# Kernel tuning notes

Hardware: AMD Instinct MI355X
Metric: run time of the kernel (lower is better)

## Reference

```python
"""One inference step (prompt group + sample group) of a hybrid decoder trunk.

Each layer is one conditioned, gated, parallel-branch mixer sub-layer with DeepNorm post-normalisation:
  shift, scale, gate = split(c @ w_cond + b_cond)            (adaLN conditioning, per sequence)
  h   = x * (1 + scale) + shift                               (x is the post-normalised residual stream)
  [lru_x | lru_z | ssd_z | ssd_xBC | ssd_dt | merge_logits] = h @ w_in   (ONE combined input projection)
  branch A (Hawk/Griffin RG-LRU): conv4(lru_x) -> RG-LRU -> * silu(lru_z) -> @ w_lru_proj
  branch B (Mamba-2 SSD):         silu(conv4(ssd_xBC)) -> chunked SSD (+D skip) -> gated RMSNorm with silu(ssd_z) -> @ w_ssd_proj
  m   = sigmoid(g_A) * A + sigmoid(g_B) * B                   (per-channel learned merge gates)
  x  <- LayerNorm(alpha * x + gate * (m @ w_out)),  alpha = (2*DEPTH)^(1/4)

Inputs:
  x_prompt (BATCH, SEQ, D_MODEL), x_sample (DEC_BATCH, DEC_SEQ, D_MODEL)
  state_lru_h    (DEPTH, DEC_BATCH, D_LRU)
  state_lru_conv (DEPTH, DEC_BATCH, CONV_W-1, D_LRU)
  state_ssd_h    (DEPTH, DEC_BATCH, SSD_HEADS, SSD_HEAD_DIM, SSD_STATE)
  state_ssd_conv (DEPTH, DEC_BATCH, CONV_W-1, SSD_CONV_DIM)
  c_prompt (BATCH, D_MODEL), c_sample (DEC_BATCH, D_MODEL), then weights (leading DEPTH axis).
Output tuple:
  (y_prompt (BATCH, SEQ, D_MODEL), y_sample (DEC_BATCH, DEC_SEQ, D_MODEL),
   lru_h_prompt (DEPTH, BATCH, D_LRU), lru_conv_prompt (DEPTH, BATCH, CONV_W-1, D_LRU),
   ssd_h_prompt (DEPTH, BATCH, SSD_HEADS, SSD_HEAD_DIM, SSD_STATE), ssd_conv_prompt (DEPTH, BATCH, CONV_W-1, SSD_CONV_DIM),
   lru_h_sample (DEPTH, DEC_BATCH, D_LRU), lru_conv_sample (DEPTH, DEC_BATCH, CONV_W-1, D_LRU),
   ssd_h_sample (DEPTH, DEC_BATCH, SSD_HEADS, SSD_HEAD_DIM, SSD_STATE), ssd_conv_sample (DEPTH, DEC_BATCH, CONV_W-1, SSD_CONV_DIM))
"""
import math
import jax
import jax.numpy as jnp
from jax import lax

D_MODEL = 1024
BATCH = 8
SEQ = 2048
DEPTH = 1
DEC_BATCH = 128
DEC_SEQ = 1

D_LRU = D_MODEL
LRU_BLOCKS = 16
LRU_BLOCK_W = D_LRU // LRU_BLOCKS
LRU_C = 8.0
SSD_EXPAND = 2
D_SSD = SSD_EXPAND * D_MODEL
SSD_HEAD_DIM = 64
SSD_HEADS = D_SSD // SSD_HEAD_DIM
SSD_GROUPS = 4
SSD_HPG = SSD_HEADS // SSD_GROUPS
SSD_STATE = 128
SSD_CHUNK = 128
SSD_CONV_DIM = D_SSD + 2 * SSD_GROUPS * SSD_STATE
CONV_W = 4
N_IN = 2 * D_LRU + D_SSD + SSD_CONV_DIM + SSD_HEADS + 2 * D_MODEL
LN_EPS = 1e-5
RMS_EPS = 1e-5
DEEPNORM_ALPHA = (2.0 * DEPTH) ** 0.25
DEEPNORM_BETA = (8.0 * DEPTH) ** -0.25


def _layer_norm(x, g, b):
    xf = x.astype(jnp.float32)
    mu = jnp.mean(xf, -1, keepdims=True)
    var = jnp.mean(jnp.square(xf - mu), -1, keepdims=True)
    return ((xf - mu) * lax.rsqrt(var + LN_EPS) * g + b).astype(x.dtype)


def _causal_conv(u, buf, w, b):
    T = u.shape[1]
    up = jnp.concatenate([buf.astype(u.dtype), u], axis=1)
    out = b + w[0] * up[:, 0:T]
    for k in range(1, CONV_W):
        out = out + w[k] * up[:, k:k + T]
    return out, up[:, -(CONV_W - 1):]


def _linear_scan(a, b, h0):
    b = b.at[:, 0].add(a[:, 0] * h0)
    def comb(l, r):
        return (l[0] * r[0], r[0] * l[1] + r[1])
    _, h = lax.associative_scan(comb, (a, b), axis=1)
    return h


def _rg_lru(u, h0, wa, ba, wx, bx, lam, seq_start):
    Bn, T, _ = u.shape
    uf = u.astype(jnp.float32)
    ub = uf.reshape(Bn, T, LRU_BLOCKS, LRU_BLOCK_W)
    r = jax.nn.sigmoid(jnp.einsum('btnk,nkj->btnj', ub, wa).reshape(Bn, T, D_LRU) + ba)
    i = jax.nn.sigmoid(jnp.einsum('btnk,nkj->btnj', ub, wx).reshape(Bn, T, D_LRU) + bx)
    log_a = -LRU_C * r * jax.nn.softplus(-lam.astype(jnp.float32))
    a = jnp.exp(log_a)
    mult = jnp.sqrt(-jnp.expm1(2.0 * log_a))
    if seq_start:
        mult = mult.at[:, 0].set(1.0)
    h = _linear_scan(a, mult * i * uf, h0.astype(jnp.float32))
    return h, h[:, -1]


def _ssd(xh, dt, A, Bm, Cm, h0):
    Bn, T = xh.shape[0], xh.shape[1]
    L = min(SSD_CHUNK, T)
    nc = -(-T // L)
    pad = nc * L - T
    if pad:
        pw = lambda t: jnp.pad(t, [(0, 0), (0, pad)] + [(0, 0)] * (t.ndim - 2))
        xh, dt, Bm, Cm = pw(xh), pw(dt), pw(Bm), pw(Cm)
    xs = (xh.astype(jnp.float32) * dt[..., None]).reshape(Bn, nc, L, SSD_GROUPS, SSD_HPG, SSD_HEAD_DIM)
    a = (dt * A).reshape(Bn, nc, L, SSD_GROUPS, SSD_HPG)
    acs = jnp.transpose(jnp.cumsum(a, axis=2), (0, 1, 3, 4, 2))
    Bc = Bm.astype(jnp.float32).reshape(Bn, nc, L, SSD_GROUPS, SSD_STATE)
    Cc = Cm.astype(jnp.float32).reshape(Bn, nc, L, SSD_GROUPS, SSD_STATE)
    mask = jnp.tril(jnp.ones((L, L), dtype=bool))
    seg = acs[..., :, None] - acs[..., None, :]
    decay = jnp.exp(jnp.where(mask, seg, -jnp.inf))
    cb = jnp.einsum('bclgn,bcsgn->bcgls', Cc, Bc)
    y_diag = jnp.einsum('bcgls,bcghls,bcsghp->bclghp', cb, decay, xs)
    decay_end = jnp.exp(acs[..., -1:] - acs)
    states = jnp.einsum('bclgn,bcghl,bclghp->bcghpn', Bc, decay_end, xs)
    chunk_decay = jnp.exp(acs[..., -1])
    h0g = h0.astype(jnp.float32).reshape(Bn, SSD_GROUPS, SSD_HPG, SSD_HEAD_DIM, SSD_STATE)
    def step(h, inp):
        dec, s = inp
        return dec[..., None, None] * h + s, h
    h_last, h_in = lax.scan(step, h0g, (jnp.moveaxis(chunk_decay, 1, 0), jnp.moveaxis(states, 1, 0)))
    h_in = jnp.moveaxis(h_in, 0, 1)
    y_off = jnp.einsum('bclgn,bcghpn,bcghl->bclghp', Cc, h_in, jnp.exp(acs))
    y = (y_diag + y_off).reshape(Bn, nc * L, SSD_HEADS, SSD_HEAD_DIM)[:, :T]
    return y, h_last.reshape(Bn, SSD_HEADS, SSD_HEAD_DIM, SSD_STATE)


def _gated_rmsnorm(y, z, w):
    g = y.astype(jnp.float32) * jax.nn.silu(z.astype(jnp.float32))
    sh = g.shape
    gg = g.reshape(sh[:-1] + (SSD_GROUPS, D_SSD // SSD_GROUPS))
    gg = gg * lax.rsqrt(jnp.mean(gg * gg, -1, keepdims=True) + RMS_EPS)
    return gg.reshape(sh) * w


def _layer(x, c, lru_h0, lru_buf, ssd_h0, ssd_buf, seq_start,
           w_cond, b_cond, w_in, lru_conv_w, lru_conv_b, lru_wa, lru_ba, lru_wx, lru_bx, lru_lambda,
           ssd_conv_w, ssd_conv_b, ssd_dt_bias, ssd_a_log, ssd_d, ssd_norm_w,
           w_lru_proj, w_ssd_proj, w_out, ln_g, ln_b):
    Bn, T, _ = x.shape
    mod = c @ w_cond + b_cond
    shift, scale, gate = mod[:, :D_MODEL], mod[:, D_MODEL:2 * D_MODEL], mod[:, 2 * D_MODEL:]
    h = x * (1.0 + scale[:, None]) + shift[:, None]
    proj = h @ w_in
    o = 0
    lru_x = proj[..., o:o + D_LRU]; o += D_LRU
    lru_z = proj[..., o:o + D_LRU]; o += D_LRU
    ssd_z = proj[..., o:o + D_SSD]; o += D_SSD
    ssd_xbc = proj[..., o:o + SSD_CONV_DIM]; o += SSD_CONV_DIM
    ssd_dt = proj[..., o:o + SSD_HEADS]; o += SSD_HEADS
    merge_logits = proj[..., o:o + 2 * D_MODEL]
    u, lru_buf_new = _causal_conv(lru_x, lru_buf, lru_conv_w, lru_conv_b)
    hs, lru_h_new = _rg_lru(u, lru_h0, lru_wa, lru_ba, lru_wx, lru_bx, lru_lambda, seq_start)
    y_lru = hs * jax.nn.silu(lru_z.astype(jnp.float32))
    xbc, ssd_buf_new = _causal_conv(ssd_xbc, ssd_buf, ssd_conv_w, ssd_conv_b)
    xbc = jax.nn.silu(xbc)
    xs = xbc[..., :D_SSD].reshape(Bn, T, SSD_HEADS, SSD_HEAD_DIM)
    Bm = xbc[..., D_SSD:D_SSD + SSD_GROUPS * SSD_STATE].reshape(Bn, T, SSD_GROUPS, SSD_STATE)
    Cm = xbc[..., D_SSD + SSD_GROUPS * SSD_STATE:].reshape(Bn, T, SSD_GROUPS, SSD_STATE)
    dt = jax.nn.softplus((ssd_dt + ssd_dt_bias).astype(jnp.float32))
    A = -jnp.exp(ssd_a_log.astype(jnp.float32))
    y, ssd_h_new = _ssd(xs, dt, A, Bm, Cm, ssd_h0)
    y = y + ssd_d[:, None] * xs
    y_ssd = _gated_rmsnorm(y.reshape(Bn, T, D_SSD), ssd_z, ssd_norm_w)
    g = jax.nn.sigmoid(merge_logits.astype(jnp.float32))
    merged = g[..., :D_MODEL] * (y_lru @ w_lru_proj) + g[..., D_MODEL:] * (y_ssd @ w_ssd_proj)
    out = merged @ w_out
    x_new = _layer_norm(DEEPNORM_ALPHA * x + gate[:, None] * out, ln_g, ln_b).astype(x.dtype)
    return x_new, lru_h_new, lru_buf_new, ssd_h_new, ssd_buf_new


def setup_inputs(seed: int = 0) -> dict:
    key = jax.random.key(seed)
    ks = jax.random.split(key, 32)
    f32 = jnp.float32
    nrm = lambda k, shape, s: (jax.random.normal(k, shape, f32) * s)
    Dp = DEPTH
    a_c = jax.random.uniform(ks[20], (Dp, D_LRU), f32, 0.9, 0.999)
    s_l = a_c ** (1.0 / LRU_C)
    lru_lambda = jnp.log(s_l) - jnp.log1p(-s_l)
    dt0 = jnp.exp(jax.random.uniform(ks[21], (Dp, SSD_HEADS), f32, math.log(1e-3), math.log(1e-1)))
    ssd_dt_bias = dt0 + jnp.log(-jnp.expm1(-dt0))
    return {
        "x_prompt": nrm(ks[0], (BATCH, SEQ, D_MODEL), 1.0),
        "x_sample": nrm(ks[1], (DEC_BATCH, DEC_SEQ, D_MODEL), 1.0),
        "state_lru_h": nrm(ks[2], (Dp, DEC_BATCH, D_LRU), 0.5),
        "state_lru_conv": nrm(ks[3], (Dp, DEC_BATCH, CONV_W - 1, D_LRU), 1.0),
        "state_ssd_h": nrm(ks[4], (Dp, DEC_BATCH, SSD_HEADS, SSD_HEAD_DIM, SSD_STATE), 0.1),
        "state_ssd_conv": nrm(ks[5], (Dp, DEC_BATCH, CONV_W - 1, SSD_CONV_DIM), 1.0),
        "c_prompt": nrm(ks[6], (BATCH, D_MODEL), 1.0),
        "c_sample": nrm(ks[7], (DEC_BATCH, D_MODEL), 1.0),
        "w_cond": nrm(ks[8], (Dp, D_MODEL, 3 * D_MODEL), 0.2 * D_MODEL ** -0.5),
        "b_cond": nrm(ks[9], (Dp, 3 * D_MODEL), 0.02),
        "w_in": nrm(ks[10], (Dp, D_MODEL, N_IN), D_MODEL ** -0.5),
        "lru_conv_w": nrm(ks[11], (Dp, CONV_W, D_LRU), CONV_W ** -0.5),
        "lru_conv_b": nrm(ks[12], (Dp, D_LRU), 0.02),
        "lru_wa": nrm(ks[13], (Dp, LRU_BLOCKS, LRU_BLOCK_W, LRU_BLOCK_W), LRU_BLOCK_W ** -0.5),
        "lru_ba": nrm(ks[14], (Dp, D_LRU), 0.02),
        "lru_wx": nrm(ks[15], (Dp, LRU_BLOCKS, LRU_BLOCK_W, LRU_BLOCK_W), LRU_BLOCK_W ** -0.5),
        "lru_bx": nrm(ks[16], (Dp, D_LRU), 0.02),
        "lru_lambda": lru_lambda,
        "ssd_conv_w": nrm(ks[17], (Dp, CONV_W, SSD_CONV_DIM), CONV_W ** -0.5),
        "ssd_conv_b": nrm(ks[18], (Dp, SSD_CONV_DIM), 0.02),
        "ssd_dt_bias": ssd_dt_bias,
        "ssd_a_log": jnp.log(jax.random.uniform(ks[22], (Dp, SSD_HEADS), f32, 1.0, 16.0)),
        "ssd_d": 1.0 + nrm(ks[23], (Dp, SSD_HEADS), 0.1),
        "ssd_norm_w": 1.0 + nrm(ks[24], (Dp, D_SSD), 0.1),
        "w_lru_proj": nrm(ks[25], (Dp, D_LRU, D_MODEL), DEEPNORM_BETA * D_LRU ** -0.5),
        "w_ssd_proj": nrm(ks[26], (Dp, D_SSD, D_MODEL), DEEPNORM_BETA * D_SSD ** -0.5),
        "w_out": nrm(ks[27], (Dp, D_MODEL, D_MODEL), DEEPNORM_BETA * D_MODEL ** -0.5),
        "ln_g": 1.0 + nrm(ks[28], (Dp, D_MODEL), 0.1),
        "ln_b": nrm(ks[29], (Dp, D_MODEL), 0.02),
    }


def reference(x_prompt, x_sample, state_lru_h, state_lru_conv, state_ssd_h, state_ssd_conv,
              c_prompt, c_sample, w_cond, b_cond, w_in, lru_conv_w, lru_conv_b, lru_wa, lru_ba,
              lru_wx, lru_bx, lru_lambda, ssd_conv_w, ssd_conv_b, ssd_dt_bias, ssd_a_log, ssd_d,
              ssd_norm_w, w_lru_proj, w_ssd_proj, w_out, ln_g, ln_b):
    xp, xs = x_prompt, x_sample
    Bp = x_prompt.shape[0]
    dt_ = x_prompt.dtype
    p_lh, p_lc, p_sh, p_sc = [], [], [], []
    s_lh, s_lc, s_sh, s_sc = [], [], [], []
    for l in range(DEPTH):
        weights = (w_cond[l], b_cond[l], w_in[l], lru_conv_w[l], lru_conv_b[l], lru_wa[l], lru_ba[l],
                   lru_wx[l], lru_bx[l], lru_lambda[l], ssd_conv_w[l], ssd_conv_b[l], ssd_dt_bias[l],
                   ssd_a_log[l], ssd_d[l], ssd_norm_w[l], w_lru_proj[l], w_ssd_proj[l], w_out[l],
                   ln_g[l], ln_b[l])
        xp, a1, a2, a3, a4 = _layer(
            xp, c_prompt,
            jnp.zeros((Bp, D_LRU), jnp.float32),
            jnp.zeros((Bp, CONV_W - 1, D_LRU), dt_),
            jnp.zeros((Bp, SSD_HEADS, SSD_HEAD_DIM, SSD_STATE), jnp.float32),
            jnp.zeros((Bp, CONV_W - 1, SSD_CONV_DIM), dt_),
            True, *weights)
        p_lh.append(a1); p_lc.append(a2); p_sh.append(a3); p_sc.append(a4)
        xs, b1, b2, b3, b4 = _layer(
            xs, c_sample, state_lru_h[l], state_lru_conv[l], state_ssd_h[l], state_ssd_conv[l],
            False, *weights)
        s_lh.append(b1); s_lc.append(b2); s_sh.append(b3); s_sc.append(b4)
    return (xp, xs,
            jnp.stack(p_lh), jnp.stack(p_lc), jnp.stack(p_sh), jnp.stack(p_sc),
            jnp.stack(s_lh), jnp.stack(s_lc), jnp.stack(s_sh), jnp.stack(s_sc))
```

## Files before the change

kernel.hip:

```cpp
#include <hip/hip_runtime.h>
#include <cstdio>
#include <cstdint>
namespace pg8 {
#define PG8_LAS __attribute__((address_space(3)))
typedef unsigned short bf16_t;
typedef short bf16x8 __attribute__((ext_vector_type(8)));
typedef float f32x4 __attribute__((ext_vector_type(4)));
typedef unsigned u32x4 __attribute__((ext_vector_type(4)));
constexpr int BM = 256, BK = 64, HALF = 128, HTB = HALF * BK * 2  , STAGE_BYTES = 8 * HTB, NXCD = 8, WGM = 8;

__host__ __device__ __forceinline__ int lds_byte(int r, int c) { const int st = (r >> 4) * 2 + (c >> 5), rr = r & 15, cc = c & 31, ob = rr * 64 + cc * 2; return st * 1024 + (ob ^ (((ob >> 9) & 1) << 5)); }
__host__ __device__ __forceinline__ void stage_rc(int b, int& R, int& C) { const int st = b / 1024, sb = b % 1024, swz = sb ^ (((sb >> 9) & 1) << 5); R = (st >> 1) * 16 + swz / 64; C = (st & 1) * 32 + (swz % 64) / 2; }
__host__ __device__ __forceinline__ int perm32(int rho) { const int n = rho >> 4, i = rho & 15; return 8 * (i >> 2) + 4 * n + (i & 3); }

struct Unit { int pm, pn; };
struct Gemm { const bf16_t* A; const bf16_t* Bt; int M, N, K; };

struct StaticOrder {
    int nM, nN, nwg, G, c;
    __host__ __device__ void init(int M, int N, int G_, int c_) { nM = M / BM; nN = N / BM; nwg = nM * nN; G = G_; c = c_; }
    __host__ __device__ bool next(int i, Unit& u) const {
        const long L = (long)i * G + c; if (L >= nwg) return false;
        int wgid = (int)L; { const int q = nwg / NXCD, r = nwg % NXCD, xcd = wgid % NXCD, off = wgid / NXCD; wgid = (xcd < r ? xcd * (q + 1) : r * (q + 1) + (xcd - r) * q) + off; }
        const int nig = WGM * nN, gid = wgid / nig, fm = gid * WGM, gsz = (nM - fm) < WGM ? (nM - fm) : WGM;
        u.pm = fm + ((wgid % nig) % gsz); u.pn = (wgid % nig) / gsz; return true;
    }
    __device__ __forceinline__ void a_ready(const Unit&) const {}
    __device__ __forceinline__ void done(const Unit&) const {}
};
__device__ __forceinline__ unsigned cvt_pk_bf16(float lo, float hi) { unsigned r; asm volatile("v_cvt_pk_bf16_f32 %0, %1, %2" : "=v"(r) : "v"(lo), "v"(hi)); return r; }
template <class Epi, class Sched, bool ALIGN_EPI = false, bool SP2 = false>
__device__ __forceinline__ void gemm_phase(PG8_LAS unsigned char* lds, const Gemm g, const Sched& S, const Epi& E) {
    const int tid = threadIdx.x, wid = __builtin_amdgcn_readfirstlane(tid >> 6), lane = tid & 63, wr = wid >> 2, wc = wid & 3, fr = lane & 15, fq = lane >> 4;
    const int K = g.K, nt = K / BK;
    unsigned voffA[2], voffB[2];
#pragma unroll
    for (int i = 0; i < 2; ++i) { int R, C; stage_rc(tid * 16 + i * 8192, R, C); const int Rb = Epi::PERM ? ((R & ~31) + perm32(R & 31)) : R;
        voffA[i] = (unsigned)(R * K + C) * 2u; voffB[i] = (unsigned)(Rb * K + C) * 2u; }
    const size_t kstep = (size_t)(BK * 2);
    const size_t hstep = (size_t)HALF * K * 2;
    const size_t tstep = 2 * hstep;
    const unsigned ldsw = (unsigned)wid * 1024u;
    const int aoff = lds_byte(wr * 64 + fr, fq * 8), boff = lds_byte(wc * 32 + fr, fq * 8);
#define PG8_SA(b, h) (((b) * 2 + (h)) * HTB)
#define PG8_SB(b, h) ((4 + (b) * 2 + (h)) * HTB)
#define PG8_STAGE(bufoff, gbase, voff) do { _Pragma("unroll") for (int _i = 0; _i < 2; ++_i) \
        __builtin_amdgcn_global_load_lds((const unsigned*)((const char*)(gbase) + (voff)[_i]), (PG8_LAS unsigned*)(lds + (bufoff) + ldsw + _i * 8192), 16, 0, 0); } while (0)
#define PG8_LDA(dst, b, h) do { _Pragma("unroll") for (int m = 0; m < 4; ++m) _Pragma("unroll") for (int k = 0; k < 2; ++k) dst[m][k] = *(const PG8_LAS bf16x8*)(lds + PG8_SA(b, h) + aoff + m * 2048 + k * 1024); } while (0)
#define PG8_LDB(dst, b, h) do { _Pragma("unroll") for (int n = 0; n < 2; ++n) _Pragma("unroll") for (int k = 0; k < 2; ++k) dst[n][k] = *(const PG8_LAS bf16x8*)(lds + PG8_SB(b, h) + boff + n * 2048 + k * 1024); } while (0)
#define PG8_MMA(ai, bj, At, Bt) do { __builtin_amdgcn_s_setprio(1); _Pragma("unroll") for (int m = 0; m < 4; ++m) _Pragma("unroll") for (int n = 0; n < 2; ++n) _Pragma("unroll") for (int k = 0; k < 2; ++k) \
        acc[ai][bj][m][n] = __builtin_amdgcn_mfma_f32_16x16x32_bf16(Bt[n][k], At[m][k], acc[ai][bj][m][n], 0, 0, 0); __builtin_amdgcn_s_setprio(0); } while (0)
#define PG8_WAIT_V(n) asm volatile("s_waitcnt vmcnt(" #n ")" ::: "memory")
#define PG8_WAIT_L(n) asm volatile("s_waitcnt lgkmcnt(" #n ")" ::: "memory")
#define PG8_BAR __builtin_amdgcn_s_barrier()
#define PG8_SCHED __builtin_amdgcn_sched_barrier(0)
    Unit cur, nxt; int ui = 0;
    if (!S.next(0, cur)) return;
    f32x4 acc[2][2][4][2];
#pragma unroll
    for (int a = 0; a < 2; ++a)
#pragma unroll
        for (int b = 0; b < 2; ++b)
#pragma unroll
            for (int m = 0; m < 4; ++m)
#pragma unroll
                for (int n = 0; n < 2; ++n) acc[a][b][m][n] = (f32x4){0.f, 0.f, 0.f, 0.f};
    bf16x8 At[4][2], B0[2][2], B1[2][2];
    const char* cA = (const char*)g.A + (size_t)cur.pm * tstep; const char* cB = (const char*)g.Bt + (size_t)cur.pn * tstep;
    S.a_ready(cur);
    if constexpr (SP2) {
        PG8_STAGE(PG8_SB(0, 0), cB, voffB); PG8_STAGE(PG8_SB(0, 1), cB + hstep, voffB); PG8_STAGE(PG8_SA(0, 0), cA, voffA); PG8_STAGE(PG8_SA(0, 1), cA + hstep, voffA);
        if (wr == 1) PG8_BAR;
        PG8_WAIT_V(2); PG8_BAR;
        PG8_STAGE(PG8_SB(1, 0), cB + kstep, voffB); PG8_STAGE(PG8_SA(1, 0), cA + kstep, voffA); PG8_STAGE(PG8_SB(1, 1), cB + hstep + kstep, voffB);
        PG8_WAIT_V(6); PG8_BAR;
    } else {
        PG8_STAGE(PG8_SB(0, 0), cB, voffB); PG8_STAGE(PG8_SA(0, 0), cA, voffA); PG8_STAGE(PG8_SB(0, 1), cB + hstep, voffB); PG8_STAGE(PG8_SA(0, 1), cA + hstep, voffA);
        if (wr == 1) PG8_BAR;
        PG8_WAIT_V(4); PG8_BAR;
        PG8_STAGE(PG8_SB(1, 0), cB + kstep, voffB); PG8_STAGE(PG8_SA(1, 0), cA + kstep, voffA); PG8_STAGE(PG8_SB(1, 1), cB + hstep + kstep, voffB);
        PG8_WAIT_V(6); PG8_BAR;
    }
    for (;;) {
        const bool has_next = S.next(ui + 1, nxt);
        const char* nA = has_next ? (const char*)g.A + (size_t)nxt.pm * tstep : cA; const char* nB = has_next ? (const char*)g.Bt + (size_t)nxt.pn * tstep : cB;
        for (int t = 0; t < nt; t += 2) {
            const bool last = (t == nt - 2);
            const char* a1 = cA + (size_t)(t + 1) * kstep;
            const char* a2 = last ? nA : cA + (size_t)(t + 2) * kstep; const char* b2 = last ? nB : cB + (size_t)(t + 2) * kstep;
            const char* a3 = a2 + kstep; const char* b3 = b2 + kstep;
            if (last && has_next) S.a_ready(nxt);
            if constexpr (Epi::HOOK) { if (t >= 8 && t <= 32 && (t & 7) == 0) E.hook(acc, cur, t, wr, wc, fr, fq); }
            if constexpr (SP2) {
            PG8_LDB(B0, 0, 0); PG8_LDB(B1, 0, 1); PG8_SCHED; PG8_LDA(At, 0, 0); PG8_STAGE(PG8_SA(1, 1), a1 + hstep, voffA);
            PG8_WAIT_V(8); PG8_WAIT_L(0); PG8_BAR; PG8_MMA(0, 0, At, B0); PG8_MMA(0, 1, At, B1); PG8_BAR; PG8_SCHED;
            PG8_LDA(At, 0, 1); PG8_STAGE(PG8_SB(0, 0), b2, voffB); PG8_STAGE(PG8_SB(0, 1), b2 + hstep, voffB); PG8_STAGE(PG8_SA(0, 0), a2, voffA);
            PG8_WAIT_V(8); PG8_WAIT_L(0); PG8_BAR; PG8_MMA(1, 0, At, B0); PG8_MMA(1, 1, At, B1); PG8_BAR; PG8_SCHED;
            PG8_LDB(B0, 1, 0); PG8_LDB(B1, 1, 1); PG8_SCHED; PG8_LDA(At, 1, 0); PG8_STAGE(PG8_SA(0, 1), a2 + hstep, voffA);
            PG8_WAIT_V(8); PG8_WAIT_L(0); PG8_BAR; PG8_MMA(0, 0, At, B0); PG8_MMA(0, 1, At, B1); PG8_BAR; PG8_SCHED;
            PG8_LDA(At, 1, 1); PG8_STAGE(PG8_SB(1, 0), b3, voffB); PG8_STAGE(PG8_SB(1, 1), b3 + hstep, voffB); PG8_STAGE(PG8_SA(1, 0), a3, voffA);
            PG8_WAIT_V(8); PG8_WAIT_L(0); PG8_BAR; PG8_MMA(1, 0, At, B0); PG8_MMA(1, 1, At, B1); PG8_BAR; PG8_SCHED;
            } else {
            PG8_LDB(B0, 0, 0); PG8_SCHED; PG8_LDA(At, 0, 0); PG8_STAGE(PG8_SA(1, 1), a1 + hstep, voffA);
            PG8_WAIT_L(8); PG8_BAR; PG8_WAIT_L(0); PG8_MMA(0, 0, At, B0); PG8_BAR; PG8_SCHED;
            PG8_LDB(B1, 0, 1); PG8_STAGE(PG8_SB(0, 0), b2, voffB);
            PG8_BAR; PG8_WAIT_L(0); PG8_MMA(0, 1, At, B1); PG8_BAR;
            PG8_LDA(At, 0, 1); PG8_STAGE(PG8_SA(0, 0), a2, voffA);
            PG8_BAR; PG8_WAIT_L(0); PG8_MMA(1, 0, At, B0); PG8_BAR; PG8_SCHED;
            PG8_STAGE(PG8_SB(0, 1), b2 + hstep, voffB);
            PG8_WAIT_V(6); PG8_BAR; PG8_MMA(1, 1, At, B1); PG8_BAR;
            PG8_LDB(B0, 1, 0); PG8_SCHED; PG8_LDA(At, 1, 0); PG8_STAGE(PG8_SA(0, 1), a2 + hstep, voffA);
            PG8_WAIT_L(8); PG8_BAR; PG8_WAIT_L(0); PG8_MMA(0, 0, At, B0); PG8_BAR; PG8_SCHED;
            PG8_LDB(B1, 1, 1); PG8_STAGE(PG8_SB(1, 0), b3, voffB);
            PG8_BAR; PG8_WAIT_L(0); PG8_MMA(0, 1, At, B1); PG8_BAR;
            PG8_LDA(At, 1, 1); PG8_STAGE(PG8_SA(1, 0), a3, voffA);
            PG8_BAR; PG8_WAIT_L(0); PG8_MMA(1, 0, At, B0); PG8_BAR; PG8_SCHED;
            PG8_STAGE(PG8_SB(1, 1), b3 + hstep, voffB);
            PG8_WAIT_V(6); PG8_BAR; PG8_MMA(1, 1, At, B1); PG8_BAR;
            }
        }
        if constexpr (ALIGN_EPI) { if (wr == 0) PG8_BAR; }
        if constexpr (!Epi::AFTER_DRAIN) { E(acc, cur, wr, wc, fr, fq); S.done(cur); }
        if (!has_next) break;
#pragma unroll
        for (int a = 0; a < 2; ++a)
#pragma unroll
            for (int b = 0; b < 2; ++b)
#pragma unroll
                for (int m = 0; m < 4; ++m)
#pragma unroll
                    for (int n = 0; n < 2; ++n) acc[a][b][m][n] = (f32x4){0.f, 0.f, 0.f, 0.f};
        cur = nxt; cA = nA; cB = nB; ++ui;
        if constexpr (ALIGN_EPI) { if (wr == 1) PG8_BAR; }
    }
    PG8_WAIT_V(0);
    if constexpr (!ALIGN_EPI) { if (wr == 0) PG8_BAR; }
    PG8_BAR;
    if constexpr (Epi::AFTER_DRAIN) { E.fused(acc, cur, wr, wc, fr, fq, lds, wid, lane); S.done(cur); }
#undef PG8_SA
#undef PG8_SB
#undef PG8_STAGE
#undef PG8_LDA
#undef PG8_LDB
#undef PG8_MMA
#undef PG8_WAIT_V
#undef PG8_WAIT_L
#undef PG8_BAR
#undef PG8_SCHED
}
}

#ifndef MK_N_LAUNCHES
#define MK_N_LAUNCHES 1
#endif
constexpr int N_LAUNCHES = MK_N_LAUNCHES;
constexpr int N_PHASES = 7;
constexpr int D = 1024, TSEQ = 2048, NB_P = 8, NB_S = 128;
constexpr int MP = NB_P * TSEQ;
constexpr int MTOT = MP + NB_S;
constexpr int MPAD = 16640;
constexpr int NPAD = 9472;
constexpr int C_LX = 0, C_LZ = 1024, C_SZ = 2048, C_XBC = 4096, C_MG = 7168, C_DT = 9216;
constexpr int NHEAD = 32;
constexpr float LN_EPS = 1e-5f, RMS_EPS = 1e-5f;
constexpr float ALPHA = 1.189207115002721f;
constexpr size_t O_Y = 0, O_LHP = 16908288, O_LCP = 16916480, O_SHP = 16941056, O_SCP = 19038208,
                 O_LHS = 19111936, O_LCS = 19243008, O_SHS = 19636224, O_SCS = 53190656, O_END = 54370304;
constexpr size_t MiB = 1u << 20;
constexpr size_t WS_CTL = 0, CTL_ZERO_BYTES = 64 * 1024;
constexpr size_t WS_MOD = 1 * MiB, WS_GWT = 3 * MiB, WS_DT = 4 * MiB, WS_SSQ = 7 * MiB, WS_WOUT = 10 * MiB, WS_WSSD = 12 * MiB, WS_WLRU = 16 * MiB,
                 WS_WIN = 18 * MiB, WS_H = 37 * MiB, WS_YSSD = 70 * MiB, WS_YLRU = 136 * MiB, WS_PROJ = 169 * MiB, WS_TBUF = 470 * MiB, WS_END = 503 * MiB;
static_assert(WS_WIN + (size_t)NPAD * 1024 * 2 <= WS_H && WS_H + (size_t)MPAD * 1024 * 2 <= WS_YSSD && WS_YSSD + (size_t)MPAD * 2048 * 2 <= WS_YLRU && WS_YLRU + (size_t)MPAD * 1024 * 2 <= WS_PROJ
              && WS_PROJ + (size_t)MPAD * NPAD * 2 <= WS_TBUF && WS_TBUF + (size_t)MPAD * 1024 * 2 <= WS_END, "ws map");
constexpr int LDS_BYTES = 155648;
constexpr int MISC_OFF = 155648 - 256;

#define LAS __attribute__((address_space(3)))
typedef unsigned short bf16_t;
typedef float f32x4 __attribute__((ext_vector_type(4)));
typedef float f32x2 __attribute__((ext_vector_type(2)));
typedef short bf16x8 __attribute__((ext_vector_type(8)));
typedef unsigned u32x4 __attribute__((ext_vector_type(4)));
typedef unsigned u32x2 __attribute__((ext_vector_type(2)));

__device__ __forceinline__ unsigned pk2(float lo, float hi) { return pg8::cvt_pk_bf16(lo, hi); }
__device__ __forceinline__ float bflo(unsigned w) { return __uint_as_float(w << 16); }
__device__ __forceinline__ float bfhi(unsigned w) { return __uint_as_float(w & 0xffff0000u); }
__device__ __forceinline__ float bf1(bf16_t v) { return __uint_as_float(((unsigned)v) << 16); }
__device__ __forceinline__ float fexp(float x) { return __builtin_amdgcn_exp2f(x * 1.4426950408889634f); }
__device__ __forceinline__ float frcp(float x) { return __builtin_amdgcn_rcpf(x); }
__device__ __forceinline__ float sigm(float x) { return frcp(1.f + fexp(-x)); }
__device__ __forceinline__ float silu(float x) { return x * sigm(x); }
__device__ __forceinline__ float softplus_acc(float x) { return fmaxf(x, 0.f) + log1pf(expf(-fabsf(x))); }
__device__ __forceinline__ float neg_expm1(float x) {
    const float p = -x * (1.f + x * (0.5f + x * (0.16666667f + x * (0.041666668f + x * (0.0083333338f + x * 0.0013888889f)))));
    const float q = 1.f - fexp(x);
    return x > -0.3f ? p : q;
}
__device__ __forceinline__ float wave_sum(float v) {
#pragma unroll
    for (int o = 1; o < 64; o <<= 1) v += __shfl_xor(v, o);
    return v;
}
#define LDS_WAIT() asm volatile("s_waitcnt lgkmcnt(0)" ::: "memory")
#define VM_WAIT() asm volatile("s_waitcnt vmcnt(0)" ::: "memory")
#define CFENCE() asm volatile("" ::: "memory")
#define LAUNDER(v) asm volatile("" : "+v"(v))

#define XB_TMO      128
#define XB_XCNT(j)  (256  + 64 * (j))
#define XB_XSUB(j)  (1280 + 64 * (j))
#define XB_XGEN(j)  (2304 + 64 * (j))
#define XB_TOP      3328
#define XB_TOPGEN   3392
#define XCD_BAR_WORDS 3456
#define XB_SPIN_CAP (1u << 18)
__device__ __forceinline__ unsigned xb_ld(unsigned* p)              { return __hip_atomic_load(p, __ATOMIC_RELAXED, __HIP_MEMORY_SCOPE_AGENT); }
__device__ __forceinline__ unsigned xb_add(unsigned* p, unsigned v) { return __hip_atomic_fetch_add(p, v, __ATOMIC_RELAXED, __HIP_MEMORY_SCOPE_AGENT); }
__device__ __forceinline__ unsigned xb_xcc_id() { return (unsigned)__builtin_amdgcn_s_getreg((3 << 11) | 20) & 0xFu; }
#define XB_SPIN(cond, bar) do { unsigned _sp = 0; while (cond) { __builtin_amdgcn_s_sleep(1); \
    if ((++_sp & 255u) == 0u) { if (xb_ld(&(bar)[XB_TMO])) break; if (_sp > XB_SPIN_CAP) { atomicAdd(&(bar)[XB_TMO], 1u); break; } } } } while (0)
struct XcdBarrier { unsigned* bar; unsigned x; volatile LAS unsigned* st; };
__device__ __forceinline__ XcdBarrier xcd_barrier_post(unsigned* bar, volatile LAS unsigned* st) {
    XcdBarrier b; b.bar = bar; b.x = xb_xcc_id(); b.st = st;
    if (threadIdx.x == 0) (void)xb_add(&bar[XB_XCNT(b.x)], 1u);
    return b;
}
__device__ __forceinline__ void xcd_barrier_complete(unsigned* bar, unsigned x, unsigned& nloc, unsigned& nx) {
    const unsigned G = gridDim.x * gridDim.y * gridDim.z;
    unsigned sum, cnt, mine, sp = 0u;
    for (;;) {
        sum = 0u; cnt = 0u; mine = 0u;
#pragma unroll
        for (unsigned j = 0; j < 16; ++j) { const unsigned c = xb_ld(&bar[XB_XCNT(j)]); sum += c; cnt += (c > 0u) ? 1u : 0u; mine = (j == x) ? c : mine; }
        if (sum == G) break;
        __builtin_amdgcn_s_sleep(1);
        if ((++sp & 255u) == 0u) { if (xb_ld(&bar[XB_TMO])) break; if (sp > XB_SPIN_CAP) { atomicAdd(&bar[XB_TMO], 1u); break; } }
    }
    nloc = mine > 0u ? mine : 1u; nx = cnt > 0u ? cnt : 1u;
}
__device__ __forceinline__ void xcd_barrier(const XcdBarrier& b) {
    asm volatile("s_waitcnt vmcnt(0)" ::: "memory");
    __syncthreads();
    if (threadIdx.x == 0) {
        unsigned* bar = b.bar;
        __builtin_amdgcn_s_waitcnt(0);
        unsigned nloc = b.st[0], nx = b.st[1];
        if (nloc == 0u) { xcd_barrier_complete(bar, b.x, nloc, nx); b.st[0] = nloc; b.st[1] = nx; }
        const unsigned old = xb_add(&bar[XB_XSUB(b.x)], 1u);
        const unsigned gen = old / nloc;
        if (old + 1u == (gen + 1u) * nloc) {
            __builtin_amdgcn_fence(__ATOMIC_RELEASE, "agent");
            asm volatile("s_waitcnt vmcnt(0)" ::: "memory");
            const unsigned og = xb_add(&bar[XB_TOP], 1u);
            const unsigned tg = og / nx;
            if (og + 1u == (tg + 1u) * nx) xb_add(&bar[XB_TOPGEN], 1u);
            else XB_SPIN(xb_ld(&bar[XB_TOPGEN]) == tg, bar);
            __builtin_amdgcn_fence(__ATOMIC_ACQUIRE, "agent");
            xb_add(&bar[XB_XGEN(b.x)], 1u);
            asm volatile("s_waitcnt vmcnt(0)" ::: "memory");
        } else {
            XB_SPIN(xb_ld(&bar[XB_XGEN(b.x)]) == gen, bar);
            __builtin_amdgcn_fence(__ATOMIC_ACQUIRE, "agent");
            asm volatile("s_waitcnt vmcnt(0)" ::: "memory");
        }
    }
    __syncthreads();
}

struct Args { const float* in[29]; float* out; unsigned char* ws; int ph_lo, ph_hi; };
enum { I_XP = 0, I_XS, I_SLH, I_SLC, I_SSH, I_SSC, I_CP, I_CS, I_WCOND, I_BCOND, I_WIN, I_LCW, I_LCB, I_LWA, I_LBA, I_LWX, I_LBX, I_LAM,
       I_SCW, I_SCB, I_DTB, I_ALOG, I_SD, I_NORMW, I_WLRU, I_WSSD, I_WOUT, I_LNG, I_LNB };

__device__ __forceinline__ void transpose_item(const float* W, int ldw, int k0, int n0, bf16_t* WT, int ldt, int drow0, int dcol0, const float* kscale, LAS float* scr, int lane) {
#pragma unroll 8
    for (int i = 0; i < 32; ++i) { const int kk = 2 * i + (lane >> 5); float v = W[(size_t)(k0 + kk) * ldw + n0 + (lane & 31)]; if (kscale) v *= kscale[k0 + kk]; scr[kk * 33 + (lane & 31)] = v; }
    LDS_WAIT();
    const int c = lane & 7;
#pragma unroll
    for (int j = 0; j < 4; ++j) { const int n = (lane >> 3) + 8 * j; const LAS float* s = scr + (8 * c) * 33 + n;
        u32x4 o; o.x = pk2(s[0 * 33], s[1 * 33]); o.y = pk2(s[2 * 33], s[3 * 33]); o.z = pk2(s[4 * 33], s[5 * 33]); o.w = pk2(s[6 * 33], s[7 * 33]);
        *(u32x4*)(WT + (size_t)(drow0 + n) * ldt + dcol0 + 8 * c) = o; }
    LDS_WAIT();
}

__device__ __forceinline__ void p0_mod(const Args& a, LAS unsigned char* lds, int blk) {
    const int tid = threadIdx.x, lane = tid & 63, wid = __builtin_amdgcn_readfirstlane(tid >> 6), fr = lane & 15, fq = lane >> 4;
    const float* wc = a.in[I_WCOND]; const int n0 = blk * 16;
    float* MOD = (float*)(a.ws + WS_MOD);
    f32x4 acc[9];
#pragma unroll
    for (int i = 0; i < 9; ++i) acc[i] = (f32x4){0.f, 0.f, 0.f, 0.f};
    for (int ks = 0; ks < 4; ++ks) {
        const int k0 = (wid * 4 + ks) * 32 + 8 * fq;
        float bv[8];
#pragma unroll
        for (int j = 0; j < 8; ++j) bv[j] = wc[(size_t)(k0 + j) * 3072 + n0 + fr];
        union { bf16x8 v; unsigned u[4]; } bfr;
#pragma unroll
        for (int j = 0; j < 4; ++j) bfr.u[j] = pk2(bv[2 * j], bv[2 * j + 1]);
#pragma unroll
        for (int rt = 0; rt < 9; ++rt) {
            int row = 16 * rt + fr; row = row > 135 ? 135 : row;
            const float* src = row < 8 ? a.in[I_CP] + (size_t)row * 1024 : a.in[I_CS] + (size_t)(row - 8) * 1024;
            const f32x4 lo = *(const f32x4*)(src + k0), hi = *(const f32x4*)(src + k0 + 4);
            union { bf16x8 v; unsigned u[4]; } afr;
            afr.u[0] = pk2(lo[0], lo[1]); afr.u[1] = pk2(lo[2], lo[3]); afr.u[2] = pk2(hi[0], hi[1]); afr.u[3] = pk2(hi[2], hi[3]);
            acc[rt] = __builtin_amdgcn_mfma_f32_16x16x32_bf16(afr.v, bfr.v, acc[rt], 0, 0, 0);
        }
    }
    LAS float* red = (LAS float*)lds;
#pragma unroll
    for (int rt = 0; rt < 9; ++rt) *(LAS f32x4*)(red + ((wid * 9 + rt) * 64 + lane) * 4) = acc[rt];
    __syncthreads();
    for (int idx = tid; idx < 9 * 256; idx += 512) {
        const int rt = idx >> 8, rem = idx & 255, ln = rem >> 2, r = rem & 3;
        float s = 0.f;
#pragma unroll
        for (int w = 0; w < 8; ++w) s += red[((w * 9 + rt) * 64 + ln) * 4 + r];
        const int row = 16 * rt + 4 * (ln >> 4) + r, n = n0 + (ln & 15);
        if (row < 136) MOD[(size_t)row * 3072 + n] = s + a.in[I_BCOND][n];
    }
    __syncthreads();
}

__device__ __forceinline__ void p0_prep(const Args& a, LAS unsigned char* lds) {
    const int tid = threadIdx.x, lane = tid & 63, wid = __builtin_amdgcn_readfirstlane(tid >> 6);
    const int G = gridDim.x;
    for (int blk = blockIdx.x; blk < 192; blk += G) p0_mod(a, lds, blk);
    LAS float* scr = (LAS float*)(lds + wid * 16384);
    bf16_t* WIN = (bf16_t*)(a.ws + WS_WIN); bf16_t* WSSD = (bf16_t*)(a.ws + WS_WSSD); bf16_t* WLRU = (bf16_t*)(a.ws + WS_WLRU); bf16_t* WOUT = (bf16_t*)(a.ws + WS_WOUT); bf16_t* GWT = (bf16_t*)(a.ws + WS_GWT);
    const int gw = blockIdx.x * 8 + wid, NGW = G * 8;
    constexpr int I_A = 16 * 289, I_B = 32 * 32, I_C = 16 * 32, I_D = 16 * 32, I_E = 64;
    for (int it = gw; it < I_A + I_B + I_C + I_D + I_E; it += NGW) {
        int r = it;
        if (r < I_A) { const int kb = r / 289, nb = r % 289, n0 = 32 * nb; const int drow = n0 < 7168 ? n0 : (n0 < 7200 ? C_DT : n0 - 32);
            transpose_item(a.in[I_WIN], 9248, 64 * kb, n0, WIN, 1024, drow, 64 * kb, nullptr, scr, lane); continue; } r -= I_A;
        if (r < I_B) { const int kb = r / 32, nb = r % 32; transpose_item(a.in[I_WSSD], 1024, 64 * kb, 32 * nb, WSSD, 2048, 32 * nb, 64 * kb, a.in[I_NORMW], scr, lane); continue; } r -= I_B;
        if (r < I_C) { const int kb = r / 32, nb = r % 32; transpose_item(a.in[I_WLRU], 1024, 64 * kb, 32 * nb, WLRU, 1024, 32 * nb, 64 * kb, nullptr, scr, lane); continue; } r -= I_C;
        if (r < I_D) { const int kb = r / 32, nb = r % 32; transpose_item(a.in[I_WOUT], 1024, 64 * kb, 32 * nb, WOUT, 1024, 32 * nb, 64 * kb, nullptr, scr, lane); continue; } r -= I_D;
        { const int gate = r >> 5, m = (r >> 1) & 15, nb = r & 1;
            transpose_item(a.in[gate ? I_LWX : I_LWA] + (size_t)m * 4096, 64, 0, 32 * nb, GWT + (size_t)m * 8192, 64, gate * 64 + 32 * nb, 0, nullptr, scr, lane); }
    }
}

__device__ __forceinline__ void p1_modulate(const Args& a) {
    const int tid = threadIdx.x, lane = tid & 63, wid = __builtin_amdgcn_readfirstlane(tid >> 6);
    const int gw = blockIdx.x * 8 + wid, NGW = gridDim.x * 8;
    const float* MOD = (const float*)(a.ws + WS_MOD); bf16_t* H = (bf16_t*)(a.ws + WS_H);
    for (int row = gw; row < MTOT; row += NGW) {
        const int bi = row < MP ? (row >> 11) : (8 + row - MP);
        const float* x = row < MP ? a.in[I_XP] + (size_t)row * D : a.in[I_XS] + (size_t)(row - MP) * D;
        const float* md = MOD + (size_t)bi * 3072;
#pragma unroll
        for (int j = 0; j < 4; ++j) { const int c = 4 * lane + 256 * j;
            const f32x4 xv = *(const f32x4*)(x + c), sh = *(const f32x4*)(md + c), sc = *(const f32x4*)(md + 1024 + c);
            const f32x4 v = xv * (sc + 1.0f) + sh;
            u32x2 o; o.x = pk2(v[0], v[1]); o.y = pk2(v[2], v[3]);
            *(u32x2*)(H + (size_t)row * D + c) = o; }
    }
}

struct EpiProj {
    static constexpr bool PERM = true, AFTER_DRAIN = false, HOOK = false;
    bf16_t* O; float* DT;
    __device__ __forceinline__ void hook(pg8::f32x4 (&)[2][2][4][2], const pg8::Unit&, int, int, int, int, int) const {}
    __device__ __forceinline__ void operator()(const pg8::f32x4 (&acc)[2][2][4][2], const pg8::Unit& u, int wr, int wc, int fr, int fq) const {
        const int row0 = u.pm * 256 + wr * 64 + fr, col0 = u.pn * 256 + wc * 32 + 8 * fq;
#pragma unroll
        for (int ai = 0; ai < 2; ++ai)
#pragma unroll
            for (int m = 0; m < 4; ++m) { const int row = row0 + ai * 128 + m * 16; bf16_t* rowp = O + (size_t)row * NPAD + col0;
#pragma unroll
                for (int bj = 0; bj < 2; ++bj) { const pg8::f32x4 v0 = acc[ai][bj][m][0], v1 = acc[ai][bj][m][1];
                    u32x4 w; w.x = pk2(v0[0], v0[1]); w.y = pk2(v0[2], v0[3]); w.z = pk2(v1[0], v1[1]); w.w = pk2(v1[2], v1[3]);
                    *(u32x4*)(rowp + bj * 128) = w; }
                if (u.pn == 36 && wc == 0) { float* dp = DT + (size_t)row * 32 + 8 * fq; *(f32x4*)dp = acc[ai][0][m][0]; *(f32x4*)(dp + 4) = acc[ai][0][m][1]; } }
    }
};

__device__ __forceinline__ void mul4_inplace(pg8::f32x4& v, float f) {
    float x0 = v[0], x1 = v[1], x2 = v[2], x3 = v[3];
    asm("v_mul_f32_e32 %0, %1, %0" : "+v"(x0) : "v"(f)); asm("v_mul_f32_e32 %0, %1, %0" : "+v"(x1) : "v"(f));
    asm("v_mul_f32_e32 %0, %1, %0" : "+v"(x2) : "v"(f)); asm("v_mul_f32_e32 %0, %1, %0" : "+v"(x3) : "v"(f));
    v[0] = x0; v[1] = x1; v[2] = x2; v[3] = x3;
}
struct EpiLruT {
    static constexpr bool PERM = true, AFTER_DRAIN = false, HOOK = false;
    bf16_t* T; const bf16_t* PROJ;
    __device__ __forceinline__ void hook(pg8::f32x4 (&)[2][2][4][2], const pg8::Unit&, int, int, int, int, int) const {}
    __device__ __forceinline__ void operator()(const pg8::f32x4 (&acc)[2][2][4][2], const pg8::Unit& u, int wr, int wc, int fr, int fq) const {
        const int row0 = u.pm * 256 + wr * 64 + fr, col0 = u.pn * 256 + wc * 32 + 8 * fq;
#pragma unroll
        for (int ai = 0; ai < 2; ++ai)
#pragma unroll
            for (int m = 0; m < 4; ++m) { const int row = row0 + ai * 128 + m * 16;
#pragma unroll
                for (int bj = 0; bj < 2; ++bj) { const u32x4 la = *(const u32x4*)(PROJ + (size_t)row * NPAD + C_MG + col0 + bj * 128);
                    const pg8::f32x4 v0 = acc[ai][bj][m][0], v1 = acc[ai][bj][m][1];
                    u32x4 w; w.x = pk2(v0[0] * sigm(bflo(la[0])), v0[1] * sigm(bfhi(la[0]))); w.y = pk2(v0[2] * sigm(bflo(la[1])), v0[3] * sigm(bfhi(la[1])));
                    w.z = pk2(v1[0] * sigm(bflo(la[2])), v1[1] * sigm(bfhi(la[2]))); w.w = pk2(v1[2] * sigm(bflo(la[3])), v1[3] * sigm(bfhi(la[3])));
                    *(u32x4*)(T + (size_t)row * D + col0 + bj * 128) = w; CFENCE(); } }
    }
};
struct EpiMerge {
#ifndef HOOK_ON
#define HOOK_ON true
#endif
    static constexpr bool PERM = true, AFTER_DRAIN = false, HOOK = HOOK_ON;
    bf16_t* O; const bf16_t* T; const bf16_t* PROJ; const float* SSQ;
    __device__ __forceinline__ float ms(const float* p) const { const f32x4 a = *(const f32x4*)p, b = *(const f32x4*)(p + 4); return ((a[0] + a[1]) + (a[2] + a[3]) + (b[0] + b[1]) + (b[2] + b[3])) * (1.0f / 512.0f) + RMS_EPS; }
    __device__ __forceinline__ void hook(pg8::f32x4 (&acc)[2][2][4][2], const pg8::Unit& u, int t, int wr, int wc, int fr, int fq) const {
        if (t > 24) return;
        LAUNDER(fr);
        const int row0 = u.pm * 256 + wr * 64 + fr;
        const int g = (t >> 3) - 1;
#pragma unroll
        for (int ai = 0; ai < 2; ++ai)
#pragma unroll
            for (int m = 0; m < 4; ++m) { const int row = row0 + ai * 128 + m * 16; const float* sp = SSQ + (size_t)row * 32 + 8 * g;
                const float f = sqrtf(ms(sp + 8) * frcp(ms(sp)));
#pragma unroll
                for (int bj = 0; bj < 2; ++bj)
#pragma unroll
                    for (int n = 0; n < 2; ++n) mul4_inplace(acc[ai][bj][m][n], f);
                CFENCE(); }
    }
    __device__ __forceinline__ void operator()(const pg8::f32x4 (&acc)[2][2][4][2], const pg8::Unit& u, int wr, int wc, int fr, int fq) const {
        const int row0 = u.pm * 256 + wr * 64 + fr, col0 = u.pn * 256 + wc * 32 + 8 * fq;
#pragma unroll
        for (int ai = 0; ai < 2; ++ai)
#pragma unroll
            for (int m = 0; m < 4; ++m) { const int row = row0 + ai * 128 + m * 16; const float rs3 = __builtin_amdgcn_rsqf(ms(SSQ + (size_t)row * 32 + 24));
#pragma unroll
                for (int bj = 0; bj < 2; ++bj) { const u32x4 lb = *(const u32x4*)(PROJ + (size_t)row * NPAD + C_MG + 1024 + col0 + bj * 128);
                    const u32x4 tv = *(const u32x4*)(T + (size_t)row * D + col0 + bj * 128);
                    const pg8::f32x4 v0 = acc[ai][bj][m][0] * rs3, v1 = acc[ai][bj][m][1] * rs3;
                    u32x4 w; w.x = pk2(bflo(tv[0]) + v0[0] * sigm(bflo(lb[0])), bfhi(tv[0]) + v0[1] * sigm(bfhi(lb[0]))); w.y = pk2(bflo(tv[1]) + v0[2] * sigm(bflo(lb[1])), bfhi(tv[1]) + v0[3] * sigm(bfhi(lb[1])));
                    w.z = pk2(bflo(tv[2]) + v1[0] * sigm(bflo(lb[2])), bfhi(tv[2]) + v1[1] * sigm(bfhi(lb[2]))); w.w = pk2(bflo(tv[3]) + v1[2] * sigm(bflo(lb[3])), bfhi(tv[3]) + v1[3] * sigm(bfhi(lb[3])));
                    *(u32x4*)(O + (size_t)row * D + col0 + bj * 128) = w; CFENCE(); } }
    }
};

struct EpiOut {
    static constexpr bool PERM = false, AFTER_DRAIN = false, HOOK = false;
    float* out; const float* xp; const float* xs; const float* MOD;
    __device__ __forceinline__ void hook(pg8::f32x4 (&)[2][2][4][2], const pg8::Unit&, int, int, int, int, int) const {}
    __device__ __forceinline__ void operator()(const pg8::f32x4 (&acc)[2][2][4][2], const pg8::Unit& u, int wr, int wc, int fr, int fq) const {
        const int row0 = u.pm * 256 + wr * 64 + fr, col0 = u.pn * 256 + wc * 32 + 4 * fq;
#pragma unroll
        for (int ai = 0; ai < 2; ++ai)
#pragma unroll
            for (int m = 0; m < 4; ++m) { const int row = row0 + ai * 128 + m * 16;
                if (row < MTOT) {
                    const int bi = row < MP ? (row >> 11) : (8 + row - MP);
                    const float* x = row < MP ? xp + (size_t)row * D : xs + (size_t)(row - MP) * D;
                    const float* gt = MOD + (size_t)bi * 3072 + 2048;
#pragma unroll
                    for (int bj = 0; bj < 2; ++bj)
#pragma unroll
                        for (int n = 0; n < 2; ++n) { const int c = col0 + bj * 128 + n * 16;
                            const f32x4 xv = *(const f32x4*)(x + c), gv = *(const f32x4*)(gt + c);
                            *(f32x4*)(out + (size_t)row * D + c) = xv * ALPHA + gv * acc[ai][bj][m][n]; } } }
    }
};

__device__ __forceinline__ bf16x8 ldfrag(const LAS unsigned char* base, int stride, int row0, int k0, int fr, int fq) {
    return *(const LAS bf16x8*)(base + (row0 + fr) * stride + (k0 + 8 * fq) * 2);
}
__device__ __forceinline__ float bfx(const u32x4& v, int e) { return (e & 1) ? bfhi(v[e >> 1]) : bflo(v[e >> 1]); }
__device__ __forceinline__ float bfx2(const u32x2& v, int e) { return (e & 1) ? bfhi(v[e >> 1]) : bflo(v[e >> 1]); }

template <class T> __device__ __forceinline__ T ldg(const void* ubase, size_t uoff, unsigned voff) { return *(const T*)((const char*)ubase + uoff + (size_t)voff); }
template <class T> __device__ __forceinline__ void stg(void* ubase, size_t uoff, unsigned voff, T v) { *(T*)((char*)ubase + uoff + (size_t)voff) = v; }

__device__ __forceinline__ void ssd_prompt_item(const Args& a, LAS unsigned char* lds, int b, int h) {
    const int wid = __builtin_amdgcn_readfirstlane(threadIdx.x >> 6);
    const int g = h >> 3;
    constexpr int RS = 272, MATB = 128 * RS, HALFB = 64 * RS;
    constexpr int O_CC = 0, O_BC = MATB, O_BCT = 2 * MATB, O_XST = 3 * MATB, O_HB = 3 * MATB + HALFB, O_TAB = 3 * MATB + 2 * HALFB;
    LAS float* tab = (LAS float*)(lds + O_TAB) + wid * 256;
    const bf16_t* PROJ = (const bf16_t*)(a.ws + WS_PROJ); const float* DT = (const float*)(a.ws + WS_DT);
    bf16_t* YSSD = (bf16_t*)(a.ws + WS_YSSD); float* SSQ = (float*)(a.ws + WS_SSQ);
    const float A_h = -expf(a.in[I_ALOG][h]), D_h = a.in[I_SD][h], dtb = a.in[I_DTB][h];
    const float* cw = a.in[I_SCW]; const float* cb = a.in[I_SCB];
    const int l0 = 16 * wid;
    f32x4 sacc[4];
#pragma unroll
    for (int i = 0; i < 4; ++i) sacc[i] = (f32x4){0.f, 0.f, 0.f, 0.f};

    for (int c = 0; c < 16; ++c) {
        const size_t R0 = (size_t)b * TSEQ + 128 * c;
        float acs_last;
        {
            int t_ = threadIdx.x; LAUNDER(t_); const int lane = t_ & 63;
            const unsigned voD = (unsigned)(lane * 32 + h) * 4u;
            float dt0 = ldg<float>(DT, R0 * 128, voD), dt1 = ldg<float>(DT, (R0 + 64) * 128, voD);
            dt0 = softplus_acc(dt0 + dtb); dt1 = softplus_acc(dt1 + dtb);
            float s0 = dt0 * A_h, s1 = dt1 * A_h;
#pragma unroll
            for (int o = 1; o < 64; o <<= 1) { const float t0 = __shfl_up(s0, o), t1 = __shfl_up(s1, o); if (lane >= o) { s0 += t0; s1 += t1; } }
            s1 += __shfl(s0, 63);
            acs_last = __shfl(s1, 63);
            tab[lane] = s0; tab[64 + lane] = s1; tab[128 + lane] = dt0; tab[192 + lane] = dt1;
            LDS_WAIT(); CFENCE();
        }
        {
            int t_ = threadIdx.x; LAUNDER(t_);
            const int mat = t_ >> 8, tg = (t_ & 255) >> 4, oc = t_ & 15;
            const int chBC = 2048 + mat * 512 + g * 128 + 8 * oc;
            const unsigned voBC = (unsigned)((8 * tg) * NPAD + C_XBC + chBC) * 2u;
            u32x4 rawBC[11];
#pragma unroll
            for (int i = 0; i < 11; ++i) { const int tok = 8 * tg - 3 + i;
                if (c == 0 && tok < 0) rawBC[i] = (u32x4){0u, 0u, 0u, 0u};
                else rawBC[i] = ldg<u32x4>(PROJ, (R0 + i - 3) * (size_t)(NPAD * 2), voBC); }
            LAS unsigned char* rowp = lds + (mat ? O_CC : O_BC) + (8 * tg) * RS + 16 * oc;
            LAS unsigned char* colp = lds + O_BCT + (8 * oc) * RS + 16 * tg;
            LAS float* tabp = tab + 8 * tg;
#pragma unroll
            for (int hc = 0; hc < 2; ++hc) {
                f32x4 w[4], bv;
#pragma unroll
                for (int k = 0; k < 4; ++k) w[k] = ldg<f32x4>(cw, (size_t)(k * 3072 + 4 * hc) * 4, (unsigned)chBC * 4u);
                bv = ldg<f32x4>(cb, (size_t)(4 * hc) * 4, (unsigned)chBC * 4u);
                float oprev[4]; unsigned colpk[4][4];
#pragma unroll
                for (int j = 0; j < 8; ++j) {
                    float o[4];
#pragma unroll
                    for (int e = 0; e < 4; ++e) {
                        const int ee = 4 * hc + e;
                        float v = bv[e] + w[0][e] * bfx(rawBC[j], ee) + w[1][e] * bfx(rawBC[j + 1], ee) + w[2][e] * bfx(rawBC[j + 2], ee) + w[3][e] * bfx(rawBC[j + 3], ee);
                        o[e] = silu(v); }
                    u32x2 rp; rp.x = pk2(o[0], o[1]); rp.y = pk2(o[2], o[3]);
                    *(LAS u32x2*)(rowp + j * RS + 8 * hc) = rp;
                    if (mat == 0) {
                        const float de = fexp(acs_last - tabp[j]);
#pragma unroll
                        for (int e = 0; e < 4; ++e) { const float sv = o[e] * de; if (j & 1) colpk[e][j >> 1] = pk2(oprev[e], sv); else oprev[e] = sv; }
                    }
                }
                if (mat == 0) {
#pragma unroll
                    for (int e = 0; e < 4; ++e) { u32x4 cp; cp.x = colpk[e][0]; cp.y = colpk[e][1]; cp.z = colpk[e][2]; cp.w = colpk[e][3];
                        *(LAS u32x4*)(colp + (4 * hc + e) * RS) = cp; }
                }
                CFENCE();
            }
        }
        {
            int t_ = threadIdx.x; LAUNDER(t_);
            const int tg4 = t_ >> 4, qc = t_ & 15;
            const int chX = h * 64 + 4 * qc;
            const unsigned voX = (unsigned)((4 * tg4) * NPAD + C_XBC + chX) * 2u;
            u32x2 rawX[7];
#pragma unroll
            for (int i = 0; i < 7; ++i) { const int tok = 4 * tg4 - 3 + i;
                if (c == 0 && tok < 0) rawX[i] = (u32x2){0u, 0u};
                else rawX[i] = ldg<u32x2>(PROJ, (R0 + i - 3) * (size_t)(NPAD * 2), voX); }
            f32x4 w[4], bv;
#pragma unroll
            for (int k = 0; k < 4; ++k) w[k] = ldg<f32x4>(cw, (size_t)(k * 3072) * 4, (unsigned)chX * 4u);
            bv = ldg<f32x4>(cb, 0, (unsigned)chX * 4u);
            const f32x4 dt4 = *(const LAS f32x4*)(tab + 128 + 4 * tg4);
            float o[4][4];
#pragma unroll
            for (int j = 0; j < 4; ++j)
#pragma unroll
                for (int e = 0; e < 4; ++e) {
                    float v = bv[e] + w[0][e] * bfx2(rawX[j], e) + w[1][e] * bfx2(rawX[j + 1], e) + w[2][e] * bfx2(rawX[j + 2], e) + w[3][e] * bfx2(rawX[j + 3], e);
                    o[j][e] = silu(v) * dt4[j]; }
            LAS unsigned char* xp = lds + O_XST + (4 * qc) * RS + 8 * tg4;
#pragma unroll
            for (int e = 0; e < 4; ++e) { u32x2 cp; cp.x = pk2(o[0][e], o[1][e]); cp.y = pk2(o[2][e], o[3][e]);
                *(LAS u32x2*)(xp + e * RS) = cp; }
        }
        __syncthreads();
        f32x4 yacc[4], cbv[8];
        {
            int t_ = threadIdx.x; LAUNDER(t_); const int lane = t_ & 63, fr = lane & 15, fq = lane >> 4;
            const LAS unsigned char* fb = lds + fr * RS + 16 * fq;
            bf16x8 cf[4];
#pragma unroll
            for (int k = 0; k < 4; ++k) cf[k] = *(const LAS bf16x8*)(fb + O_CC + l0 * RS + 64 * k);
#pragma unroll
            for (int i = 0; i < 4; ++i) yacc[i] = (f32x4){0.f, 0.f, 0.f, 0.f};
            if (c > 0) {
#pragma unroll
                for (int pt = 0; pt < 4; ++pt)
#pragma unroll
                    for (int k = 0; k < 4; ++k) yacc[pt] = __builtin_amdgcn_mfma_f32_16x16x32_bf16(*(const LAS bf16x8*)(fb + O_HB + 16 * pt * RS + 64 * k), cf[k], yacc[pt], 0, 0, 0);
                const float ea = fexp(tab[l0 + fr]);
#pragma unroll
                for (int pt = 0; pt < 4; ++pt) yacc[pt] *= ea;
            }
#pragma unroll
            for (int st = 0; st < 8; ++st) { cbv[st] = (f32x4){0.f, 0.f, 0.f, 0.f};
#pragma unroll
                for (int k = 0; k < 4; ++k) cbv[st] = __builtin_amdgcn_mfma_f32_16x16x32_bf16(*(const LAS bf16x8*)(fb + O_BC + 16 * st * RS + 64 * k), cf[k], cbv[st], 0, 0, 0); }
            const float dec = fexp(acs_last);
#pragma unroll
            for (int pt = 0; pt < 4; ++pt) sacc[pt] *= dec;
#pragma unroll
            for (int k = 0; k < 4; ++k) { const bf16x8 bt = *(const LAS bf16x8*)(fb + O_BCT + l0 * RS + 64 * k);
#pragma unroll
                for (int pt = 0; pt < 4; ++pt) sacc[pt] = __builtin_amdgcn_mfma_f32_16x16x32_bf16(bt, *(const LAS bf16x8*)(fb + O_XST + 16 * pt * RS + 64 * k), sacc[pt], 0, 0, 0); }
        }
        __syncthreads();
        {
            int t_ = threadIdx.x; LAUNDER(t_); const int lane = t_ & 63, fr = lane & 15, fq = lane >> 4;
            const int l = l0 + fr; const float acs_l = tab[l], dl = D_h * frcp(tab[128 + l]);
            LAS unsigned char* mrow = lds + O_BC + l * RS + 8 * fq;
#pragma unroll
            for (int st = 0; st < 8; ++st) { const f32x4 as = *(const LAS f32x4*)(tab + 16 * st + 4 * fq);
                float m[4];
#pragma unroll
                for (int r = 0; r < 4; ++r) { const int sidx = 16 * st + 4 * fq + r; float v = cbv[st][r] * fexp(acs_l - as[r]); v = (sidx <= l) ? v : 0.f; m[r] = (sidx == l) ? v + dl : v; }
                u32x2 mp; mp.x = pk2(m[0], m[1]); mp.y = pk2(m[2], m[3]);
                *(LAS u32x2*)(mrow + 32 * st) = mp; }
            LDS_WAIT(); CFENCE();
            const LAS unsigned char* fb = lds + fr * RS + 16 * fq;
            const int kmax = wid >> 1;
            for (int k = 0; k <= kmax; ++k) { const bf16x8 mf = *(const LAS bf16x8*)(fb + O_BC + l0 * RS + 64 * k);
#pragma unroll
                for (int pt = 0; pt < 4; ++pt) yacc[pt] = __builtin_amdgcn_mfma_f32_16x16x32_bf16(*(const LAS bf16x8*)(fb + O_XST + 16 * pt * RS + 64 * k), mf, yacc[pt], 0, 0, 0); }
            const unsigned voZ = (unsigned)(fr * NPAD + C_SZ + h * 64 + 4 * fq) * 2u;
            const unsigned voY = (unsigned)(fr * 2048 + h * 64 + 4 * fq) * 2u, voS = (unsigned)(fr * 32 + h) * 4u;
            float ss = 0.f;
#pragma unroll
            for (int pt = 0; pt < 4; ++pt) {
                const u32x2 zr = ldg<u32x2>(PROJ, (R0 + l0) * (size_t)(NPAD * 2) + 32 * pt, voZ);
                const float g0 = yacc[pt][0] * silu(bflo(zr[0])), g1 = yacc[pt][1] * silu(bfhi(zr[0])), g2 = yacc[pt][2] * silu(bflo(zr[1])), g3 = yacc[pt][3] * silu(bfhi(zr[1]));
                ss += (g0 * g0 + g1 * g1) + (g2 * g2 + g3 * g3);
                u32x2 o; o.x = pk2(g0, g1); o.y = pk2(g2, g3);
                stg<u32x2>(YSSD, (R0 + l0) * (size_t)(2048 * 2) + 32 * pt, voY, o); }
            ss += __shfl_xor(ss, 16); ss += __shfl_xor(ss, 32);
            if (fq == 0) stg<float>(SSQ, (R0 + l0) * 128, voS, ss);
        }
        __syncthreads();
        if (c < 15) {
            int t_ = threadIdx.x; LAUNDER(t_); const int lane = t_ & 63, fr = lane & 15, fq = lane >> 4;
            LAS unsigned char* hp = lds + O_HB + fr * RS + (l0 + 4 * fq) * 2;
#pragma unroll
            for (int pt = 0; pt < 4; ++pt) { u32x2 o; o.x = pk2(sacc[pt][0], sacc[pt][1]); o.y = pk2(sacc[pt][2], sacc[pt][3]);
                *(LAS u32x2*)(hp + 16 * pt * RS) = o; }
        }
    }
    {
        const int lane = threadIdx.x & 63, fr = lane & 15, fq = lane >> 4;
        float* so = a.out + O_SHP + ((size_t)(b * NHEAD + h) * 64) * 128;
#pragma unroll
        for (int pt = 0; pt < 4; ++pt) *(f32x4*)(so + (size_t)(16 * pt + fr) * 128 + l0 + 4 * fq) = sacc[pt];
    }
    __syncthreads();
}

__device__ __forceinline__ void lru_prompt_item(const Args& a, LAS unsigned char* lds, int b, int nb, int half) {
    const int tid = threadIdx.x, lane = tid & 63, wid = __builtin_amdgcn_readfirstlane(tid >> 6), fr = lane & 15, fq = lane >> 4;
    constexpr int US = 144;
    LAS unsigned char* ub = lds;
    LAS unsigned char* gwl = lds + 18432;
    LAS unsigned char* uf = lds + 27648;
    LAS float* tot = (LAS float*)(lds + 46080);
    const bf16_t* PROJ = (const bf16_t*)(a.ws + WS_PROJ); bf16_t* YLRU = (bf16_t*)(a.ws + WS_YLRU);
    const bf16_t* GWT = (const bf16_t*)(a.ws + WS_GWT) + (size_t)nb * 8192;
    { const int r = tid >> 3, ck = tid & 7; const int srow = r < 32 ? half * 32 + r : 64 + half * 32 + (r - 32);
        *(LAS u32x4*)(gwl + r * US + 16 * ck) = *(const u32x4*)(GWT + (size_t)srow * 64 + 8 * ck); }
    const int tg = tid >> 4, qc = tid & 15;
    const int chq = nb * 64 + 4 * qc;
    f32x4 cwv[4], cbv;
#pragma unroll
    for (int k = 0; k < 4; ++k) cwv[k] = *(const f32x4*)(a.in[I_LCW] + k * 1024 + chq);
    cbv = *(const f32x4*)(a.in[I_LCB] + chq);
    float ba[2], bx[2], cl[2], carry[2];
#pragma unroll
    for (int ci = 0; ci < 2; ++ci) { const int ch = nb * 64 + half * 32 + 16 * ci + fr; ba[ci] = a.in[I_LBA][ch]; bx[ci] = a.in[I_LBX][ch]; cl[ci] = -8.0f * softplus_acc(-a.in[I_LAM][ch]); carry[ci] = 0.f; }
    const int t0w = 16 * wid;
    for (int c = 0; c < 16; ++c) {
        const size_t R0 = (size_t)b * TSEQ + 128 * c;
        u32x2 raw[7];
#pragma unroll
        for (int i = 0; i < 7; ++i) { const int tok = 4 * tg - 3 + i;
            if (c == 0 && tok < 0) raw[i] = (u32x2){0u, 0u};
            else raw[i] = *(const u32x2*)(PROJ + (R0 + tok) * NPAD + C_LX + chq); }
        bf16_t zr[2][4];
#pragma unroll
        for (int ci = 0; ci < 2; ++ci)
#pragma unroll
            for (int r = 0; r < 4; ++r) zr[ci][r] = PROJ[(R0 + t0w + 4 * fq + r) * NPAD + C_LZ + nb * 64 + half * 32 + 16 * ci + fr];
        {
            float o[4][4];
#pragma unroll
            for (int j = 0; j < 4; ++j)
#pragma unroll
                for (int e = 0; e < 4; ++e) o[j][e] = cbv[e] + cwv[0][e] * bfx2(raw[j], e) + cwv[1][e] * bfx2(raw[j + 1], e) + cwv[2][e] * bfx2(raw[j + 2], e) + cwv[3][e] * bfx2(raw[j + 3], e);
#pragma unroll
            for (int j = 0; j < 4; ++j) { u32x2 p; p.x = pk2(o[j][0], o[j][1]); p.y = pk2(o[j][2], o[j][3]);
                *(LAS u32x2*)(ub + (4 * tg + j) * US + 8 * qc) = p;
                if ((qc >> 3) == half) *(LAS f32x4*)(uf + (4 * tg + j) * US + 16 * (qc & 7)) = (f32x4){o[j][0], o[j][1], o[j][2], o[j][3]}; }
        }
        __syncthreads();
        f32x4 ga[4];
#pragma unroll
        for (int jt = 0; jt < 4; ++jt) { ga[jt] = (f32x4){0.f, 0.f, 0.f, 0.f};
#pragma unroll
            for (int k = 0; k < 2; ++k) ga[jt] = __builtin_amdgcn_mfma_f32_16x16x32_bf16(ldfrag(ub, US, t0w, 32 * k, fr, fq), ldfrag(gwl, US, 16 * jt, 32 * k, fr, fq), ga[jt], 0, 0, 0); }
        float Ar[2][4], Br[2][4];
#pragma unroll
        for (int ci = 0; ci < 2; ++ci) {
            float Aacc = 1.f, Bacc = 0.f;
#pragma unroll
            for (int r = 0; r < 4; ++r) {
                const float u = *(const LAS float*)(uf + (t0w + 4 * fq + r) * US + 4 * (16 * ci + fr));
                const float rg = sigm(ga[ci][r] + ba[ci]), ig = sigm(ga[2 + ci][r] + bx[ci]);
                const float la = cl[ci] * rg, av = fexp(la);
                float mult = sqrtf(neg_expm1(2.0f * la));
                if (c == 0 && wid == 0 && fq == 0 && r == 0) mult = 1.0f;
                const float bb = mult * ig * u;
                Bacc = av * Bacc + bb; Aacc = av * Aacc; Ar[ci][r] = Aacc; Br[ci][r] = Bacc; }
        }
        float Ap[2], Bp[2];
#pragma unroll
        for (int ci = 0; ci < 2; ++ci) { Ap[ci] = 1.f; Bp[ci] = 0.f;
#pragma unroll
            for (int k = 0; k < 3; ++k) { const float Ak = __shfl(Ar[ci][3], 16 * k + fr), Bk = __shfl(Br[ci][3], 16 * k + fr); if (k < fq) { Bp[ci] = Ak * Bp[ci] + Bk; Ap[ci] = Ak * Ap[ci]; } }
            if (fq == 3) { LAS float* tp = tot + (((c & 1) * 8 + wid) * 32 + 16 * ci + fr) * 2; tp[0] = Ar[ci][3] * Ap[ci]; tp[1] = Ar[ci][3] * Bp[ci] + Br[ci][3]; } }
        __syncthreads();
#pragma unroll
        for (int ci = 0; ci < 2; ++ci) {
            float hin = carry[ci], hw = 0.f;
#pragma unroll
            for (int w = 0; w < 8; ++w) { const LAS float* tp = tot + (((c & 1) * 8 + w) * 32 + 16 * ci + fr) * 2; if (w == wid) hw = hin; hin = tp[0] * hin + tp[1]; }
            carry[ci] = hin;
            const float hs = Ap[ci] * hw + Bp[ci];
            const int ch = half * 32 + 16 * ci + fr;
#pragma unroll
            for (int r = 0; r < 4; ++r) { const float hv = Ar[ci][r] * hs + Br[ci][r];
                const float y = hv * silu(bf1(zr[ci][r]));
                YLRU[(R0 + t0w + 4 * fq + r) * 1024 + nb * 64 + ch] = (bf16_t)(pk2(y, 0.f) & 0xffffu); }
        }
    }
    if (wid == 0 && fq == 0) {
#pragma unroll
        for (int ci = 0; ci < 2; ++ci) a.out[O_LHP + (size_t)b * 1024 + nb * 64 + half * 32 + 16 * ci + fr] = carry[ci];
    }
    __syncthreads();
}

__device__ __forceinline__ void ssd_sample_item(const Args& a, LAS unsigned char* lds, int b, int h) {
    const int tid = threadIdx.x, lane = tid & 63;
    const int g = h >> 3; const size_t row = (size_t)MP + b;
    LAS float* sv = (LAS float*)lds;
    LAS float* sg = sv + 384;
    const bf16_t* PROJ = (const bf16_t*)(a.ws + WS_PROJ); bf16_t* YSSD = (bf16_t*)(a.ws + WS_YSSD);
    if (tid < 320) {
        const int cch = tid < 64 ? h * 64 + tid : (tid < 192 ? 2048 + g * 128 + (tid - 64) : 2560 + g * 128 + (tid - 192));
        const float* buf = a.in[I_SSC] + (size_t)b * 3 * 3072 + cch; const float* cw = a.in[I_SCW] + cch;
        float v = a.in[I_SCB][cch] + cw[0] * buf[0] + cw[3072] * buf[3072] + cw[2 * 3072] * buf[2 * 3072] + cw[3 * 3072] * bf1(PROJ[row * NPAD + C_XBC + cch]);
        sv[tid] = silu(v);
    } else if (tid < 384) sv[tid] = bf1(PROJ[row * NPAD + C_SZ + h * 64 + (tid - 320)]);
    const float dts = softplus_acc(((const float*)(a.ws + WS_DT))[row * 32 + h] + a.in[I_DTB][h]);
    const float dA = expf(dts * -expf(a.in[I_ALOG][h])), D_h = a.in[I_SD][h];
    __syncthreads();
    const int l32 = tid & 31, prow = tid >> 5, n0 = 4 * l32;
    const float* hin = a.in[I_SSH] + ((size_t)(b * NHEAD + h) * 64) * 128; float* hout = a.out + O_SHS + ((size_t)(b * NHEAD + h) * 64) * 128;
    const f32x4 Bv = *(const LAS f32x4*)(sv + 64 + n0), Cv = *(const LAS f32x4*)(sv + 192 + n0);
    f32x4 h0[4];
#pragma unroll
    for (int ps = 0; ps < 4; ++ps) h0[ps] = *(const f32x4*)(hin + (size_t)(ps * 16 + prow) * 128 + n0);
#pragma unroll
    for (int ps = 0; ps < 4; ++ps) { const int pp = ps * 16 + prow; const float xv = sv[pp], xdt = dts * xv;
        const f32x4 hn = h0[ps] * dA + Bv * xdt;
        *(f32x4*)(hout + (size_t)pp * 128 + n0) = hn;
        float part = (hn[0] * Cv[0] + hn[1] * Cv[1]) + (hn[2] * Cv[2] + hn[3] * Cv[3]);
#pragma unroll
        for (int o = 1; o < 32; o <<= 1) part += __shfl_xor(part, o);
        if (l32 == 0) { const float y = part + D_h * xv; const float gv = y * silu(sv[320 + pp]);
            YSSD[row * 2048 + h * 64 + pp] = (bf16_t)(pk2(gv, 0.f) & 0xffffu); sg[pp] = gv * gv; } }
    __syncthreads();
    if (tid < 64) { const float s = wave_sum(sg[lane]); if (lane == 0) ((float*)(a.ws + WS_SSQ))[row * 32 + h] = s; }
    __syncthreads();
}

__device__ __forceinline__ void lru_sample_item(const Args& a, int b, int nb, int lane) {
    const int ch = nb * 64 + lane; const size_t row = (size_t)MP + b;
    const bf16_t* PROJ = (const bf16_t*)(a.ws + WS_PROJ); bf16_t* YLRU = (bf16_t*)(a.ws + WS_YLRU);
    const float* buf = a.in[I_SLC] + (size_t)b * 3 * 1024 + ch; const float* cw = a.in[I_LCW] + ch;
    const float px = bf1(PROJ[row * NPAD + C_LX + ch]);
    const float b0 = buf[0], b1 = buf[1024], b2 = buf[2048];
    const float u = a.in[I_LCB][ch] + cw[0] * b0 + cw[1024] * b1 + cw[2048] * b2 + cw[3072] * px;
    float gr = a.in[I_LBA][ch], gi = a.in[I_LBX][ch];
    const float* wa = a.in[I_LWA] + (size_t)nb * 4096 + lane; const float* wx = a.in[I_LWX] + (size_t)nb * 4096 + lane;
#pragma unroll 8
    for (int k = 0; k < 64; ++k) { const float uk = __shfl(u, k); gr += uk * wa[k * 64]; gi += uk * wx[k * 64]; }
    const float rg = sigm(gr), ig = sigm(gi);
    const float la = -8.0f * softplus_acc(-a.in[I_LAM][ch]) * rg, av = fexp(la), mult = sqrtf(neg_expm1(2.0f * la));
    const float hv = av * a.in[I_SLH][(size_t)b * 1024 + ch] + mult * ig * u;
    a.out[O_LHS + (size_t)b * 1024 + ch] = hv;
    const float y = hv * silu(bf1(PROJ[row * NPAD + C_LZ + ch]));
    YLRU[row * 1024 + ch] = (bf16_t)(pk2(y, 0.f) & 0xffffu);
    float* lc = a.out + O_LCS + (size_t)b * 3 * 1024 + ch; lc[0] = b1; lc[1024] = b2; lc[2048] = px;
}

#ifndef P3_SUB
#define P3_SUB 31
#endif
#ifndef REP_SUB
#define REP_SUB 31
#endif
__device__ __forceinline__ void p3_mixers(const Args& a, LAS unsigned char* lds, const int sub) {
    const int tid = threadIdx.x, lane = tid & 63, wid = __builtin_amdgcn_readfirstlane(tid >> 6);
    const int G = gridDim.x, bx = blockIdx.x;
    if (sub & 1) for (int it = bx; it < 256; it += G) { const int xcd = it & 7, slot = it >> 3, pair = xcd * 4 + (slot >> 3); ssd_prompt_item(a, lds, pair >> 2, (pair & 3) * 8 + (slot & 7)); }
    if (sub & 2) for (int it = bx; it < 256; it += G) lru_prompt_item(a, lds, it >> 5, (it >> 1) & 15, it & 1);
    if (sub & 4) for (int it = bx; it < NB_S * NHEAD; it += G) ssd_sample_item(a, lds, it >> 5, it & 31);
    const int gw = bx * 8 + wid, NGW = G * 8;
    if (sub & 8) for (int it = gw; it < NB_S * 16; it += NGW) lru_sample_item(a, it >> 4, it & 15, lane);
    if (!(sub & 16)) return;
    const bf16_t* PROJ = (const bf16_t*)(a.ws + WS_PROJ);
    const int gt = bx * 512 + tid, NGT = G * 512;
    for (int i = gt; i < NB_P * 3 * 1024; i += NGT) { const int bb = i / 3072, j = (i / 1024) % 3, c = i & 1023; a.out[O_LCP + i] = bf1(PROJ[((size_t)bb * TSEQ + 2045 + j) * NPAD + C_LX + c]); }
    for (int i = gt; i < NB_P * 3 * 3072; i += NGT) { const int bb = i / 9216, j = (i / 3072) % 3, c = i % 3072; a.out[O_SCP + i] = bf1(PROJ[((size_t)bb * TSEQ + 2045 + j) * NPAD + C_XBC + c]); }
    for (int i = gt; i < NB_S * 3 * 3072; i += NGT) { const int bb = i / 9216, j = (i / 3072) % 3, c = i % 3072;
        a.out[O_SCS + i] = j < 2 ? a.in[I_SSC][(size_t)bb * 9216 + (j + 1) * 3072 + c] : bf1(PROJ[((size_t)MP + bb) * NPAD + C_XBC + c]); }
}

__device__ __forceinline__ float ms8(const float* p) { const f32x4 a = *(const f32x4*)p, b = *(const f32x4*)(p + 4); return ((a[0] + a[1]) + (a[2] + a[3]) + (b[0] + b[1]) + (b[2] + b[3])) * (1.0f / 512.0f) + RMS_EPS; }
__device__ __forceinline__ void p4_sample(const Args& a, LAS unsigned char* lds) {
    const int tid = threadIdx.x, lane = tid & 63, wid = __builtin_amdgcn_readfirstlane(tid >> 6), fr = lane & 15, fq = lane >> 4;
    const int ct = wid & 1, kq = wid >> 1;
    LAS float* red = (LAS float*)lds;
    const bf16_t* YLRU = (const bf16_t*)(a.ws + WS_YLRU); const bf16_t* YSSD = (const bf16_t*)(a.ws + WS_YSSD);
    const bf16_t* WLRU = (const bf16_t*)(a.ws + WS_WLRU); const bf16_t* WSSD = (const bf16_t*)(a.ws + WS_WSSD);
    const bf16_t* PROJ = (const bf16_t*)(a.ws + WS_PROJ); const float* SSQ = (const float*)(a.ws + WS_SSQ); bf16_t* MG = (bf16_t*)(a.ws + WS_H);
    for (int task = blockIdx.x; task < 256; task += gridDim.x) {
        const int rt = task >> 5, cg = task & 31, row0 = MP + 16 * rt, col0 = 32 * cg + 16 * ct;
        f32x4 pa = (f32x4){0.f, 0.f, 0.f, 0.f}, pb = (f32x4){0.f, 0.f, 0.f, 0.f};
        const bf16_t* ap = YLRU + (size_t)(row0 + fr) * 1024 + 256 * kq + 8 * fq; const bf16_t* bp = WLRU + (size_t)(col0 + fr) * 1024 + 256 * kq + 8 * fq;
#pragma unroll
        for (int s = 0; s < 8; ++s) pa = __builtin_amdgcn_mfma_f32_16x16x32_bf16(*(const bf16x8*)(ap + 32 * s), *(const bf16x8*)(bp + 32 * s), pa, 0, 0, 0);
        const bf16_t* ap2 = YSSD + (size_t)(row0 + fr) * 2048 + 512 * kq + 8 * fq; const bf16_t* bp2 = WSSD + (size_t)(col0 + fr) * 2048 + 512 * kq + 8 * fq;
#pragma unroll
        for (int s = 0; s < 16; ++s) pb = __builtin_amdgcn_mfma_f32_16x16x32_bf16(*(const bf16x8*)(ap2 + 32 * s), *(const bf16x8*)(bp2 + 32 * s), pb, 0, 0, 0);
#pragma unroll
        for (int r = 0; r < 4; ++r) pb[r] *= __builtin_amdgcn_rsqf(ms8(SSQ + (size_t)(row0 + 4 * fq + r) * 32 + 8 * kq));
        *(LAS f32x4*)(red + ((wid * 2 + 0) * 64 + lane) * 4) = pa; *(LAS f32x4*)(red + ((wid * 2 + 1) * 64 + lane) * 4) = pb;
        __syncthreads();
        if (tid < 128) {
            f32x4 sa = (f32x4){0.f, 0.f, 0.f, 0.f}, sb = sa;
#pragma unroll
            for (int q = 0; q < 4; ++q) { const int w = q * 2 + wid; sa += *(const LAS f32x4*)(red + ((w * 2 + 0) * 64 + lane) * 4); sb += *(const LAS f32x4*)(red + ((w * 2 + 1) * 64 + lane) * 4); }
#pragma unroll
            for (int r = 0; r < 4; ++r) { const size_t row = row0 + 4 * fq + r; const int col = 32 * cg + 16 * wid + fr;
                const float gA = sigm(bf1(PROJ[row * NPAD + C_MG + col])), gB = sigm(bf1(PROJ[row * NPAD + C_MG + 1024 + col]));
                MG[row * 1024 + col] = (bf16_t)(pk2(gA * sa[r] + gB * sb[r], 0.f) & 0xffffu); }
        }
        __syncthreads();
    }
}
__device__ __forceinline__ void p5_sample(const Args& a, LAS unsigned char* lds) {
    const int tid = threadIdx.x, lane = tid & 63, wid = __builtin_amdgcn_readfirstlane(tid >> 6), fr = lane & 15, fq = lane >> 4;
    const int ct = wid & 1, kq = wid >> 1;
    LAS float* red = (LAS float*)lds;
    const bf16_t* MG = (const bf16_t*)(a.ws + WS_H); const bf16_t* WOUT = (const bf16_t*)(a.ws + WS_WOUT); const float* MOD = (const float*)(a.ws + WS_MOD);
    for (int task = blockIdx.x; task < 256; task += gridDim.x) {
        const int rt = task >> 5, cg = task & 31, row0 = MP + 16 * rt, col0 = 32 * cg + 16 * ct;
        f32x4 pa = (f32x4){0.f, 0.f, 0.f, 0.f};
        const bf16_t* ap = MG + (size_t)(row0 + fr) * 1024 + 256 * kq + 8 * fq; const bf16_t* bp = WOUT + (size_t)(col0 + fr) * 1024 + 256 * kq + 8 * fq;
#pragma unroll
        for (int s = 0; s < 8; ++s) pa = __builtin_amdgcn_mfma_f32_16x16x32_bf16(*(const bf16x8*)(ap + 32 * s), *(const bf16x8*)(bp + 32 * s), pa, 0, 0, 0);
        *(LAS f32x4*)(red + (wid * 64 + lane) * 4) = pa;
        __syncthreads();
        if (tid < 128) {
            f32x4 sa = (f32x4){0.f, 0.f, 0.f, 0.f};
#pragma unroll
            for (int q = 0; q < 4; ++q) sa += *(const LAS f32x4*)(red + (((q * 2 + wid)) * 64 + lane) * 4);
#pragma unroll
            for (int r = 0; r < 4; ++r) { const int rs = row0 - MP + 4 * fq + r; const int col = 32 * cg + 16 * wid + fr;
                a.out[(size_t)(MP + rs) * D + col] = ALPHA * a.in[I_XS][(size_t)rs * D + col] + MOD[(size_t)(8 + rs) * 3072 + 2048 + col] * sa[r]; }
        }
        __syncthreads();
    }
}

__device__ __forceinline__ void p6_layernorm(const Args& a) {
    const int tid = threadIdx.x, lane = tid & 63, wid = __builtin_amdgcn_readfirstlane(tid >> 6);
    const int gw = blockIdx.x * 8 + wid, NGW = gridDim.x * 8;
    const float* lg = a.in[I_LNG]; const float* lb = a.in[I_LNB];
    for (int row = gw; row < MTOT; row += NGW) {
        float* p = a.out + (size_t)row * D;
        f32x4 v[4]; float s = 0.f;
#pragma unroll
        for (int j = 0; j < 4; ++j) { v[j] = *(const f32x4*)(p + 4 * lane + 256 * j); s += (v[j][0] + v[j][1]) + (v[j][2] + v[j][3]); }
        const float mean = wave_sum(s) * (1.f / D); float s2 = 0.f;
#pragma unroll
        for (int j = 0; j < 4; ++j) { v[j] = v[j] - mean; s2 += (v[j][0] * v[j][0] + v[j][1] * v[j][1]) + (v[j][2] * v[j][2] + v[j][3] * v[j][3]); }
        const float rstd = __builtin_amdgcn_rsqf(wave_sum(s2) * (1.f / D) + LN_EPS);
#pragma unroll
        for (int j = 0; j < 4; ++j) { const int c = 4 * lane + 256 * j; const f32x4 gv = *(const f32x4*)(lg + c), bv = *(const f32x4*)(lb + c);
            *(f32x4*)(p + c) = v[j] * rstd * gv + bv; }
    }
}

__global__ void __launch_bounds__(512, 2) fwd(Args args) {
    extern __shared__ __attribute__((aligned(16))) unsigned char lds_raw[];
    LAS unsigned char* lds = (LAS unsigned char*)lds_raw;
    volatile LAS unsigned* MISC = (volatile LAS unsigned*)(lds + MISC_OFF);
    const int tid = threadIdx.x;
    if (tid < 64) MISC[tid] = 0u;
    __syncthreads();
    unsigned* ctl = (unsigned*)(args.ws + WS_CTL);
    XcdBarrier bar; bar.bar = ctl + 1024; bar.x = 0; bar.st = nullptr;
    if (N_LAUNCHES == 1) bar = xcd_barrier_post(ctl + 1024, MISC + 8);
    const int lo = args.ph_lo, hi = args.ph_hi;
#ifndef ONLY_PHASE
#define ONLY_PHASE -1
#endif
#define IN(k) ((ONLY_PHASE < 0 || ONLY_PHASE == (k)) && lo <= (k) && (k) < hi)
#define SEAM(k) do { if (IN(k) && IN((k) + 1)) xcd_barrier(bar); } while (0)
    const int G = gridDim.x;
#ifndef REP_PHASE
#define REP_PHASE -1
#endif
#define NREP(k) ((REP_PHASE == (k)) ? 2 : 1)
    if (IN(0)) { for (int rp = 0; rp < NREP(0); ++rp) { p0_prep(args, lds); __syncthreads(); } } SEAM(0);
    if (IN(1)) { for (int rp = 0; rp < NREP(1); ++rp) p1_modulate(args); } SEAM(1);
    if (IN(2)) for (int rp = 0; rp < NREP(2); ++rp) {
        pg8::Gemm g{(const pg8::bf16_t*)(args.ws + WS_H), (const pg8::bf16_t*)(args.ws + WS_WIN), MPAD, NPAD, 1024};
        pg8::StaticOrder S; S.init(MPAD, NPAD, G, (int)blockIdx.x);
        EpiProj E{(bf16_t*)(args.ws + WS_PROJ), (float*)(args.ws + WS_DT)};
        pg8::gemm_phase<EpiProj, pg8::StaticOrder, true, true>(lds, g, S, E);
    } SEAM(2);
    if (IN(3)) { p3_mixers(args, lds, P3_SUB);
#if REP_PHASE == 3
        __syncthreads(); p3_mixers(args, lds, REP_SUB);
#endif
    } SEAM(3);
    if (IN(4)) for (int rp = 0; rp < NREP(4); ++rp) {
        p4_sample(args, lds);
        pg8::StaticOrder S; S.init(MP, 1024, G, (int)blockIdx.x);
        { pg8::Gemm g{(const pg8::bf16_t*)(args.ws + WS_YLRU), (const pg8::bf16_t*)(args.ws + WS_WLRU), MP, 1024, 1024};
          EpiLruT E{(bf16_t*)(args.ws + WS_TBUF), (const bf16_t*)(args.ws + WS_PROJ)};
          pg8::gemm_phase<EpiLruT, pg8::StaticOrder, true, true>(lds, g, S, E); }
        VM_WAIT(); __syncthreads();
        { pg8::Gemm g{(const pg8::bf16_t*)(args.ws + WS_YSSD), (const pg8::bf16_t*)(args.ws + WS_WSSD), MP, 1024, 2048};
          EpiMerge E{(bf16_t*)(args.ws + WS_H), (const bf16_t*)(args.ws + WS_TBUF), (const bf16_t*)(args.ws + WS_PROJ), (const float*)(args.ws + WS_SSQ)};
          pg8::gemm_phase<EpiMerge, pg8::StaticOrder, true, true>(lds, g, S, E); }
    } SEAM(4);
    if (IN(5)) for (int rp = 0; rp < NREP(5); ++rp) {
        p5_sample(args, lds);
        pg8::Gemm g{(const pg8::bf16_t*)(args.ws + WS_H), (const pg8::bf16_t*)(args.ws + WS_WOUT), MP, 1024, 1024};
        pg8::StaticOrder S; S.init(MP, 1024, G, (int)blockIdx.x);
        EpiOut E{args.out, args.in[I_XP], args.in[I_XS], (const float*)(args.ws + WS_MOD)};
        pg8::gemm_phase<EpiOut, pg8::StaticOrder, true, true>(lds, g, S, E);
    } SEAM(5);
    if (IN(6)) { p6_layernorm(args); }
#undef IN
#undef SEAM
}

extern "C" void kernel_launch(void* const* d_in, const int* in_sizes, int n_in, void* d_out, int out_size, void* d_ws, size_t ws_size, hipStream_t stream) {
    static int grid = 0;
    if (grid == 0) {
        if (n_in != 29 || (size_t)out_size != O_END || ws_size < WS_END) { fprintf(stderr, "kernel_launch: unexpected shapes: n_in %d out %d ws %zu (need %zu)\n", n_in, out_size, ws_size, (size_t)WS_END); grid = -1; return; }
        int dev = 0, cus = 0, per_cu = 0;
        if (hipGetDevice(&dev) != hipSuccess || hipDeviceGetAttribute(&cus, hipDeviceAttributeMultiprocessorCount, dev) != hipSuccess) { grid = -1; return; }
        if (hipFuncSetAttribute((const void*)fwd, hipFuncAttributeMaxDynamicSharedMemorySize, LDS_BYTES) != hipSuccess) { fprintf(stderr, "kernel_launch: hipFuncSetAttribute failed\n"); grid = -1; return; }
        if (hipOccupancyMaxActiveBlocksPerMultiprocessor(&per_cu, (const void*)fwd, 512, LDS_BYTES) != hipSuccess || per_cu < 1) { fprintf(stderr, "kernel_launch: occupancy query says %d blocks per CU\n", per_cu); (void)hipGetLastError(); per_cu = 1; }
        grid = cus;
    }
    if (grid < 0) return;
    (void)hipMemsetAsync((char*)d_ws + WS_CTL, 0, CTL_ZERO_BYTES, stream);
    Args a{};
    for (int i = 0; i < 29; ++i) a.in[i] = (const float*)d_in[i];
    a.out = (float*)d_out; a.ws = (unsigned char*)d_ws;
    if (N_LAUNCHES == 1) {
        a.ph_lo = 0; a.ph_hi = N_PHASES;
        void* kargs[] = {&a};
        hipError_t e = hipLaunchCooperativeKernel((const void*)fwd, dim3(grid), dim3(512), kargs, LDS_BYTES, stream);
        if (e != hipSuccess) fprintf(stderr, "kernel_launch: cooperative launch failed: %s (grid %d)\n", hipGetErrorString(e), grid);
    } else {
        for (int ph = 0; ph < N_PHASES; ++ph) { a.ph_lo = ph; a.ph_hi = ph + 1; hipLaunchKernelGGL(fwd, dim3(grid), dim3(512), LDS_BYTES, stream, a); }
    }
}
```

Measured before the change: 1.045 ms.

## Split SSD chunk B/C conv and CB matmul into a separate prepass phase

Adds a new phase that computes the causal conv+silu of B and C and the per-chunk C·B^T products once per (batch, chunk, group), storing them to workspace tiles aliased over dead buffers. Previously each of the 8 heads in a group recomputed these. The per-head SSD item now loads the precomputed tiles, software-prefetches the next chunk's data into registers, stages conv weights in LDS, and applies decay to B on the fly. The cost is an extra grid-wide phase boundary, extra global traffic for the tiles, and higher register pressure. The bf16 pack intrinsic also changes from inline asm to a builtin conversion.

```diff
diff --git a/kernel.hip b/kernel.hip
--- a/kernel.hip
+++ b/kernel.hip
@@ -28,7 +28,9 @@
     __device__ __forceinline__ void a_ready(const Unit&) const {}
     __device__ __forceinline__ void done(const Unit&) const {}
 };
-__device__ __forceinline__ unsigned cvt_pk_bf16(float lo, float hi) { unsigned r; asm volatile("v_cvt_pk_bf16_f32 %0, %1, %2" : "=v"(r) : "v"(lo), "v"(hi)); return r; }
+typedef float cvt_f32x2 __attribute__((ext_vector_type(2)));
+typedef __bf16 cvt_bf16x2 __attribute__((ext_vector_type(2)));
+__device__ __forceinline__ unsigned cvt_pk_bf16(float lo, float hi) { const cvt_f32x2 v = {lo, hi}; const cvt_bf16x2 r = __builtin_convertvector(v, cvt_bf16x2); return __builtin_bit_cast(unsigned, r); }
 template <class Epi, class Sched, bool ALIGN_EPI = false, bool SP2 = false>
 __device__ __forceinline__ void gemm_phase(PG8_LAS unsigned char* lds, const Gemm g, const Sched& S, const Epi& E) {
     const int tid = threadIdx.x, wid = __builtin_amdgcn_readfirstlane(tid >> 6), lane = tid & 63, wr = wid >> 2, wc = wid & 3, fr = lane & 15, fq = lane >> 4;
@@ -154,7 +156,7 @@
 #define MK_N_LAUNCHES 1
 #endif
 constexpr int N_LAUNCHES = MK_N_LAUNCHES;
-constexpr int N_PHASES = 7;
+constexpr int N_PHASES = 8;
 constexpr int D = 1024, TSEQ = 2048, NB_P = 8, NB_S = 128;
 constexpr int MP = NB_P * TSEQ;
 constexpr int MTOT = MP + NB_S;
@@ -172,6 +174,8 @@
                  WS_WIN = 18 * MiB, WS_H = 37 * MiB, WS_YSSD = 70 * MiB, WS_YLRU = 136 * MiB, WS_PROJ = 169 * MiB, WS_TBUF = 470 * MiB, WS_END = 503 * MiB;
 static_assert(WS_WIN + (size_t)NPAD * 1024 * 2 <= WS_H && WS_H + (size_t)MPAD * 1024 * 2 <= WS_YSSD && WS_YSSD + (size_t)MPAD * 2048 * 2 <= WS_YLRU && WS_YLRU + (size_t)MPAD * 1024 * 2 <= WS_PROJ
               && WS_PROJ + (size_t)MPAD * NPAD * 2 <= WS_TBUF && WS_TBUF + (size_t)MPAD * 1024 * 2 <= WS_END, "ws map");
+constexpr size_t WS_BCB = WS_H, WS_BCBT = WS_H + 16 * MiB, WS_BCC = WS_WIN;
+static_assert(WS_BCBT + 16 * MiB <= WS_YSSD && WS_BCC + 16 * MiB <= WS_H, "BC tile aliases");
 constexpr int LDS_BYTES = 155648;
 constexpr int MISC_OFF = 155648 - 256;
 
@@ -474,50 +478,31 @@
 template <class T> __device__ __forceinline__ T ldg(const void* ubase, size_t uoff, unsigned voff) { return *(const T*)((const char*)ubase + uoff + (size_t)voff); }
 template <class T> __device__ __forceinline__ void stg(void* ubase, size_t uoff, unsigned voff, T v) { *(T*)((char*)ubase + uoff + (size_t)voff) = v; }
 
-__device__ __forceinline__ void ssd_prompt_item(const Args& a, LAS unsigned char* lds, int b, int h) {
+__device__ __forceinline__ void ssd_bc_prepass(const Args& a, LAS unsigned char* lds) {
+    constexpr int RS = 272, MATB = 128 * RS;
     const int wid = __builtin_amdgcn_readfirstlane(threadIdx.x >> 6);
-    const int g = h >> 3;
-    constexpr int RS = 272, MATB = 128 * RS, HALFB = 64 * RS;
-    constexpr int O_CC = 0, O_BC = MATB, O_BCT = 2 * MATB, O_XST = 3 * MATB, O_HB = 3 * MATB + HALFB, O_TAB = 3 * MATB + 2 * HALFB;
-    LAS float* tab = (LAS float*)(lds + O_TAB) + wid * 256;
-    const bf16_t* PROJ = (const bf16_t*)(a.ws + WS_PROJ); const float* DT = (const float*)(a.ws + WS_DT);
-    bf16_t* YSSD = (bf16_t*)(a.ws + WS_YSSD); float* SSQ = (float*)(a.ws + WS_SSQ);
-    const float A_h = -expf(a.in[I_ALOG][h]), D_h = a.in[I_SD][h], dtb = a.in[I_DTB][h];
+    const bf16_t* PROJ = (const bf16_t*)(a.ws + WS_PROJ);
+    bf16_t* CBG = (bf16_t*)(a.ws + WS_BCB); bf16_t* BCBT = (bf16_t*)(a.ws + WS_BCBT); bf16_t* BCC = (bf16_t*)(a.ws + WS_BCC);
     const float* cw = a.in[I_SCW]; const float* cb = a.in[I_SCB];
-    const int l0 = 16 * wid;
-    f32x4 sacc[4];
-#pragma unroll
-    for (int i = 0; i < 4; ++i) sacc[i] = (f32x4){0.f, 0.f, 0.f, 0.f};
-
-    for (int c = 0; c < 16; ++c) {
-        const size_t R0 = (size_t)b * TSEQ + 128 * c;
-        float acs_last;
-        {
-            int t_ = threadIdx.x; LAUNDER(t_); const int lane = t_ & 63;
-            const unsigned voD = (unsigned)(lane * 32 + h) * 4u;
-            float dt0 = ldg<float>(DT, R0 * 128, voD), dt1 = ldg<float>(DT, (R0 + 64) * 128, voD);
-            dt0 = softplus_acc(dt0 + dtb); dt1 = softplus_acc(dt1 + dtb);
-            float s0 = dt0 * A_h, s1 = dt1 * A_h;
-#pragma unroll
-            for (int o = 1; o < 64; o <<= 1) { const float t0 = __shfl_up(s0, o), t1 = __shfl_up(s1, o); if (lane >= o) { s0 += t0; s1 += t1; } }
-            s1 += __shfl(s0, 63);
-            acs_last = __shfl(s1, 63);
-            tab[lane] = s0; tab[64 + lane] = s1; tab[128 + lane] = dt0; tab[192 + lane] = dt1;
-            LDS_WAIT(); CFENCE();
-        }
+    for (int tile = blockIdx.x; tile < 512; tile += gridDim.x) {
+#ifdef DBG_SYNC
+        __syncthreads();
+#endif
         {
             int t_ = threadIdx.x; LAUNDER(t_);
+            const int g = tile & 3, c = (tile >> 2) & 15, b = tile >> 6;
             const int mat = t_ >> 8, tg = (t_ & 255) >> 4, oc = t_ & 15;
             const int chBC = 2048 + mat * 512 + g * 128 + 8 * oc;
+            const size_t R0 = (size_t)b * TSEQ + 128 * c;
             const unsigned voBC = (unsigned)((8 * tg) * NPAD + C_XBC + chBC) * 2u;
-            u32x4 rawBC[11];
+            u32x4 raw[11];
 #pragma unroll
             for (int i = 0; i < 11; ++i) { const int tok = 8 * tg - 3 + i;
-                if (c == 0 && tok < 0) rawBC[i] = (u32x4){0u, 0u, 0u, 0u};
-                else rawBC[i] = ldg<u32x4>(PROJ, (R0 + i - 3) * (size_t)(NPAD * 2), voBC); }
-            LAS unsigned char* rowp = lds + (mat ? O_CC : O_BC) + (8 * tg) * RS + 16 * oc;
-            LAS unsigned char* colp = lds + O_BCT + (8 * oc) * RS + 16 * tg;
-            LAS float* tabp = tab + 8 * tg;
+                if (c == 0 && tok < 0) raw[i] = (u32x4){0u, 0u, 0u, 0u};
+                else raw[i] = ldg<u32x4>(PROJ, (R0 + i - 3) * (size_t)(NPAD * 2), voBC); }
+            bf16_t* rowp = BCC + (size_t)tile * 16384 + (8 * tg) * 128 + 8 * oc;
+            bf16_t* colp = BCBT + (size_t)tile * 16384 + (8 * oc) * 128 + 8 * tg;
+            LAS unsigned char* lrow = lds + (mat ? MATB : 0) + (8 * tg) * RS + 16 * oc;
 #pragma unroll
             for (int hc = 0; hc < 2; ++hc) {
                 f32x4 w[4], bv;
@@ -529,47 +514,133 @@
                 for (int j = 0; j < 8; ++j) {
                     float o[4];
 #pragma unroll
-                    for (int e = 0; e < 4; ++e) {
-                        const int ee = 4 * hc + e;
-                        float v = bv[e] + w[0][e] * bfx(rawBC[j], ee) + w[1][e] * bfx(rawBC[j + 1], ee) + w[2][e] * bfx(rawBC[j + 2], ee) + w[3][e] * bfx(rawBC[j + 3], ee);
-                        o[e] = silu(v); }
+                    for (int e = 0; e < 4; ++e) { const int ee = 4 * hc + e;
+                        o[e] = silu(bv[e] + w[0][e] * bfx(raw[j], ee) + w[1][e] * bfx(raw[j + 1], ee) + w[2][e] * bfx(raw[j + 2], ee) + w[3][e] * bfx(raw[j + 3], ee)); }
                     u32x2 rp; rp.x = pk2(o[0], o[1]); rp.y = pk2(o[2], o[3]);
-                    *(LAS u32x2*)(rowp + j * RS + 8 * hc) = rp;
-                    if (mat == 0) {
-                        const float de = fexp(acs_last - tabp[j]);
-#pragma unroll
-                        for (int e = 0; e < 4; ++e) { const float sv = o[e] * de; if (j & 1) colpk[e][j >> 1] = pk2(oprev[e], sv); else oprev[e] = sv; }
+                    *(LAS u32x2*)(lrow + j * RS + 8 * hc) = rp;
+                    if (mat == 1) *(u32x2*)(rowp + j * 128 + 4 * hc) = rp;
+                    else {
+#pragma unroll
+                        for (int e = 0; e < 4; ++e) { if (j & 1) colpk[e][j >> 1] = pk2(oprev[e], o[e]); else oprev[e] = o[e]; }
                     }
                 }
                 if (mat == 0) {
 #pragma unroll
                     for (int e = 0; e < 4; ++e) { u32x4 cp; cp.x = colpk[e][0]; cp.y = colpk[e][1]; cp.z = colpk[e][2]; cp.w = colpk[e][3];
-                        *(LAS u32x4*)(colp + (4 * hc + e) * RS) = cp; }
+                        *(u32x4*)(colp + (4 * hc + e) * 128) = cp; }
                 }
                 CFENCE();
             }
         }
+        __syncthreads();
+        {
+            int t_ = threadIdx.x; LAUNDER(t_); const int lane = t_ & 63, fr = lane & 15, fq = lane >> 4;
+            const int l0 = 16 * wid;
+            const LAS unsigned char* fb = lds + fr * RS + 16 * fq;
+            bf16x8 cf[4];
+#pragma unroll
+            for (int k = 0; k < 4; ++k) cf[k] = *(const LAS bf16x8*)(fb + MATB + l0 * RS + 64 * k);
+            bf16_t* op = CBG + (size_t)tile * 16384 + (l0 + fr) * 128 + 4 * fq;
+#pragma unroll
+            for (int st = 0; st < 8; ++st) { f32x4 acc = (f32x4){0.f, 0.f, 0.f, 0.f};
+#pragma unroll
+                for (int k = 0; k < 4; ++k) acc = __builtin_amdgcn_mfma_f32_16x16x32_bf16(*(const LAS bf16x8*)(fb + 16 * st * RS + 64 * k), cf[k], acc, 0, 0, 0);
+                u32x2 o; o.x = pk2(acc[0], acc[1]); o.y = pk2(acc[2], acc[3]);
+                *(u32x2*)(op + 16 * st) = o; }
+        }
+        __syncthreads();
+    }
+}
+
+struct SsdPre { u32x4 t[12]; u32x2 x[7]; float dt0, dt1; };
+__device__ __forceinline__ void ssd_prefetch(SsdPre& P, const Args& a, int b, int h, int c, int l0) {
+    int t_ = threadIdx.x; LAUNDER(t_);
+    const int lane = t_ & 63, g = h >> 3;
+    const size_t R0 = (size_t)b * TSEQ + 128 * c;
+    const size_t tile = (size_t)((b * 16 + c) * 4 + g) * 32768;
+    const unsigned vo = (unsigned)t_ * 16u;
+#pragma unroll
+    for (int i = 0; i < 4; ++i) { P.t[i] = ldg<u32x4>(a.ws + WS_BCC, tile + 8192 * i, vo); P.t[4 + i] = ldg<u32x4>(a.ws + WS_BCB, tile + 8192 * i, vo); P.t[8 + i] = ldg<u32x4>(a.ws + WS_BCBT, tile + 8192 * i, vo); }
+    const int tg4 = t_ >> 4, qc = t_ & 15;
+    const unsigned voX = (unsigned)((4 * tg4) * NPAD + C_XBC + h * 64 + 4 * qc) * 2u;
+#pragma unroll
+    for (int i = 0; i < 7; ++i) { const int tok = 4 * tg4 - 3 + i;
+        if (c == 0 && tok < 0) P.x[i] = (u32x2){0u, 0u};
+        else P.x[i] = ldg<u32x2>(a.ws + WS_PROJ, (R0 + i - 3) * (size_t)(NPAD * 2), voX); }
+    const unsigned voD = (unsigned)(lane * 32 + h) * 4u;
+    P.dt0 = ldg<float>(a.ws + WS_DT, R0 * 128, voD); P.dt1 = ldg<float>(a.ws + WS_DT, (R0 + 64) * 128, voD);
+}
+__device__ __forceinline__ void ssd_prompt_item(const Args& a, LAS unsigned char* lds, int b, int h) {
+    const int wid = __builtin_amdgcn_readfirstlane(threadIdx.x >> 6);
+    constexpr int RS = 272, MATB = 128 * RS, HALFB = 64 * RS;
+    constexpr int O_CC = 0, O_M = MATB, O_BCT = 2 * MATB, O_XST = 3 * MATB, O_HB = 3 * MATB + HALFB, O_TAB = 3 * MATB + 2 * HALFB, O_CW = O_TAB + 8 * 384 * 4;
+    LAS float* tab = (LAS float*)(lds + O_TAB) + wid * 384;
+    LAS float* cwl = (LAS float*)(lds + O_CW);
+    bf16_t* YSSD = (bf16_t*)(a.ws + WS_YSSD); float* SSQ = (float*)(a.ws + WS_SSQ);
+    const float A_h = -expf(a.in[I_ALOG][h]), D_h = a.in[I_SD][h], dtb = a.in[I_DTB][h];
+    const int l0 = 16 * wid;
+    if (threadIdx.x < 320) { const int k = threadIdx.x >> 6, ch = threadIdx.x & 63; cwl[threadIdx.x] = k < 4 ? a.in[I_SCW][k * 3072 + h * 64 + ch] : a.in[I_SCB][h * 64 + ch]; }
+    f32x4 sacc[4];
+#pragma unroll
+    for (int i = 0; i < 4; ++i) sacc[i] = (f32x4){0.f, 0.f, 0.f, 0.f};
+    SsdPre P;
+    ssd_prefetch(P, a, b, h, 0, l0);
+    __syncthreads();
+
+    for (int c = 0; c < 16; ++c) {
+        const size_t R0 = (size_t)b * TSEQ + 128 * c;
+        float acs_last2;
+        {
+            int t_ = threadIdx.x; LAUNDER(t_); const int lane = t_ & 63;
+            const float dt0 = softplus_acc(P.dt0 + dtb), dt1 = softplus_acc(P.dt1 + dtb);
+            float s0 = dt0 * (A_h * 1.4426950408889634f), s1 = dt1 * (A_h * 1.4426950408889634f);
+#pragma unroll
+            for (int o = 1; o < 64; o <<= 1) { const float t0 = __shfl_up(s0, o), t1 = __shfl_up(s1, o); if (lane >= o) { s0 += t0; s1 += t1; } }
+            s1 += __shfl(s0, 63);
+            acs_last2 = __shfl(s1, 63);
+            tab[lane] = s0; tab[64 + lane] = s1; tab[128 + lane] = dt0; tab[192 + lane] = dt1;
+            tab[256 + lane] = __builtin_amdgcn_exp2f(acs_last2 - s0); tab[320 + lane] = __builtin_amdgcn_exp2f(acs_last2 - s1);
+        }
+        LDS_WAIT(); CFENCE();
+#ifdef DBG_SYNC
+        __syncthreads();
+#endif
+        {
+            int t_ = threadIdx.x; LAUNDER(t_);
+            const int r0 = t_ >> 4, q = t_ & 15;
+            LAS unsigned char* dp = lds + r0 * RS + q * 16;
+#pragma unroll
+            for (int i = 0; i < 4; ++i) { *(LAS u32x4*)(dp + O_CC + 32 * i * RS) = P.t[i]; *(LAS u32x4*)(dp + O_BCT + 32 * i * RS) = P.t[8 + i]; }
+            const f32x4 as0 = *(const LAS f32x4*)(tab + 8 * q), as1 = *(const LAS f32x4*)(tab + 8 * q + 4);
+#pragma unroll
+            for (int i = 0; i < 4; ++i) {
+                const int l = r0 + 32 * i, d = l - 8 * q;
+                const float al = tab[l], dl = D_h * frcp(tab[128 + l]);
+                const u32x4 cbr = P.t[4 + i];
+                float m[8];
+#pragma unroll
+                for (int e = 0; e < 8; ++e) { const float cbe = (e & 1) ? bfhi(cbr[e >> 1]) : bflo(cbr[e >> 1]); const float ase = e < 4 ? as0[e] : as1[e - 4];
+                    float v = cbe * __builtin_amdgcn_exp2f(al - ase); v = (e <= d) ? v : 0.f; m[e] = (e == d) ? v + dl : v; }
+                u32x4 mp; mp.x = pk2(m[0], m[1]); mp.y = pk2(m[2], m[3]); mp.z = pk2(m[4], m[5]); mp.w = pk2(m[6], m[7]);
+                *(LAS u32x4*)(dp + O_M + 32 * i * RS) = mp; }
+        }
+#ifdef DBG_SYNC
+        __syncthreads();
+#endif
         {
             int t_ = threadIdx.x; LAUNDER(t_);
             const int tg4 = t_ >> 4, qc = t_ & 15;
-            const int chX = h * 64 + 4 * qc;
-            const unsigned voX = (unsigned)((4 * tg4) * NPAD + C_XBC + chX) * 2u;
-            u32x2 rawX[7];
-#pragma unroll
-            for (int i = 0; i < 7; ++i) { const int tok = 4 * tg4 - 3 + i;
-                if (c == 0 && tok < 0) rawX[i] = (u32x2){0u, 0u};
-                else rawX[i] = ldg<u32x2>(PROJ, (R0 + i - 3) * (size_t)(NPAD * 2), voX); }
             f32x4 w[4], bv;
 #pragma unroll
-            for (int k = 0; k < 4; ++k) w[k] = ldg<f32x4>(cw, (size_t)(k * 3072) * 4, (unsigned)chX * 4u);
-            bv = ldg<f32x4>(cb, 0, (unsigned)chX * 4u);
+            for (int k = 0; k < 4; ++k) w[k] = *(const LAS f32x4*)(cwl + 64 * k + 4 * qc);
+            bv = *(const LAS f32x4*)(cwl + 256 + 4 * qc);
             const f32x4 dt4 = *(const LAS f32x4*)(tab + 128 + 4 * tg4);
             float o[4][4];
 #pragma unroll
             for (int j = 0; j < 4; ++j)
 #pragma unroll
                 for (int e = 0; e < 4; ++e) {
-                    float v = bv[e] + w[0][e] * bfx2(rawX[j], e) + w[1][e] * bfx2(rawX[j + 1], e) + w[2][e] * bfx2(rawX[j + 2], e) + w[3][e] * bfx2(rawX[j + 3], e);
+                    float v = bv[e] + w[0][e] * bfx2(P.x[j], e) + w[1][e] * bfx2(P.x[j + 1], e) + w[2][e] * bfx2(P.x[j + 2], e) + w[3][e] * bfx2(P.x[j + 3], e);
                     o[j][e] = silu(v) * dt4[j]; }
             LAS unsigned char* xp = lds + O_XST + (4 * qc) * RS + 8 * tg4;
 #pragma unroll
@@ -577,60 +648,50 @@
                 *(LAS u32x2*)(xp + e * RS) = cp; }
         }
         __syncthreads();
-        f32x4 yacc[4], cbv[8];
+        if (c < 15) ssd_prefetch(P, a, b, h, c + 1, l0);
         {
             int t_ = threadIdx.x; LAUNDER(t_); const int lane = t_ & 63, fr = lane & 15, fq = lane >> 4;
+            u32x2 zcur[4];
+            { const unsigned voZ = (unsigned)(fr * NPAD + C_SZ + h * 64 + 4 * fq) * 2u;
+#pragma unroll
+              for (int pt = 0; pt < 4; ++pt) zcur[pt] = ldg<u32x2>(a.ws + WS_PROJ, (R0 + l0) * (size_t)(NPAD * 2) + 32 * pt, voZ); }
             const LAS unsigned char* fb = lds + fr * RS + 16 * fq;
-            bf16x8 cf[4];
-#pragma unroll
-            for (int k = 0; k < 4; ++k) cf[k] = *(const LAS bf16x8*)(fb + O_CC + l0 * RS + 64 * k);
+            f32x4 yacc[4];
 #pragma unroll
             for (int i = 0; i < 4; ++i) yacc[i] = (f32x4){0.f, 0.f, 0.f, 0.f};
             if (c > 0) {
-#pragma unroll
-                for (int pt = 0; pt < 4; ++pt)
-#pragma unroll
-                    for (int k = 0; k < 4; ++k) yacc[pt] = __builtin_amdgcn_mfma_f32_16x16x32_bf16(*(const LAS bf16x8*)(fb + O_HB + 16 * pt * RS + 64 * k), cf[k], yacc[pt], 0, 0, 0);
-                const float ea = fexp(tab[l0 + fr]);
+                bf16x8 cf[4];
+#pragma unroll
+                for (int k = 0; k < 4; ++k) cf[k] = *(const LAS bf16x8*)(fb + O_CC + l0 * RS + 64 * k);
+#pragma unroll
+                for (int k = 0; k < 4; ++k)
+#pragma unroll
+                    for (int pt = 0; pt < 4; ++pt) yacc[pt] = __builtin_amdgcn_mfma_f32_16x16x32_bf16(*(const LAS bf16x8*)(fb + O_HB + 16 * pt * RS + 64 * k), cf[k], yacc[pt], 0, 0, 0);
+                const float ea = __builtin_amdgcn_exp2f(tab[l0 + fr]);
 #pragma unroll
                 for (int pt = 0; pt < 4; ++pt) yacc[pt] *= ea;
             }
-#pragma unroll
-            for (int st = 0; st < 8; ++st) { cbv[st] = (f32x4){0.f, 0.f, 0.f, 0.f};
-#pragma unroll
-                for (int k = 0; k < 4; ++k) cbv[st] = __builtin_amdgcn_mfma_f32_16x16x32_bf16(*(const LAS bf16x8*)(fb + O_BC + 16 * st * RS + 64 * k), cf[k], cbv[st], 0, 0, 0); }
-            const float dec = fexp(acs_last);
+            const float dec = __builtin_amdgcn_exp2f(acs_last2);
 #pragma unroll
             for (int pt = 0; pt < 4; ++pt) sacc[pt] *= dec;
 #pragma unroll
-            for (int k = 0; k < 4; ++k) { const bf16x8 bt = *(const LAS bf16x8*)(fb + O_BCT + l0 * RS + 64 * k);
-#pragma unroll
-                for (int pt = 0; pt < 4; ++pt) sacc[pt] = __builtin_amdgcn_mfma_f32_16x16x32_bf16(bt, *(const LAS bf16x8*)(fb + O_XST + 16 * pt * RS + 64 * k), sacc[pt], 0, 0, 0); }
-        }
-        __syncthreads();
-        {
-            int t_ = threadIdx.x; LAUNDER(t_); const int lane = t_ & 63, fr = lane & 15, fq = lane >> 4;
-            const int l = l0 + fr; const float acs_l = tab[l], dl = D_h * frcp(tab[128 + l]);
-            LAS unsigned char* mrow = lds + O_BC + l * RS + 8 * fq;
-#pragma unroll
-            for (int st = 0; st < 8; ++st) { const f32x4 as = *(const LAS f32x4*)(tab + 16 * st + 4 * fq);
-                float m[4];
-#pragma unroll
-                for (int r = 0; r < 4; ++r) { const int sidx = 16 * st + 4 * fq + r; float v = cbv[st][r] * fexp(acs_l - as[r]); v = (sidx <= l) ? v : 0.f; m[r] = (sidx == l) ? v + dl : v; }
-                u32x2 mp; mp.x = pk2(m[0], m[1]); mp.y = pk2(m[2], m[3]);
-                *(LAS u32x2*)(mrow + 32 * st) = mp; }
-            LDS_WAIT(); CFENCE();
-            const LAS unsigned char* fb = lds + fr * RS + 16 * fq;
+            for (int k = 0; k < 4; ++k) {
+                const u32x4 braw = *(const LAS u32x4*)(fb + O_BCT + l0 * RS + 64 * k);
+                const f32x4 d0 = *(const LAS f32x4*)(tab + 256 + 32 * k + 8 * fq), d1 = *(const LAS f32x4*)(tab + 260 + 32 * k + 8 * fq);
+                union { bf16x8 v; unsigned u[4]; } bt;
+                bt.u[0] = pk2(bflo(braw[0]) * d0[0], bfhi(braw[0]) * d0[1]); bt.u[1] = pk2(bflo(braw[1]) * d0[2], bfhi(braw[1]) * d0[3]);
+                bt.u[2] = pk2(bflo(braw[2]) * d1[0], bfhi(braw[2]) * d1[1]); bt.u[3] = pk2(bflo(braw[3]) * d1[2], bfhi(braw[3]) * d1[3]);
+#pragma unroll
+                for (int pt = 0; pt < 4; ++pt) sacc[pt] = __builtin_amdgcn_mfma_f32_16x16x32_bf16(bt.v, *(const LAS bf16x8*)(fb + O_XST + 16 * pt * RS + 64 * k), sacc[pt], 0, 0, 0); }
             const int kmax = wid >> 1;
-            for (int k = 0; k <= kmax; ++k) { const bf16x8 mf = *(const LAS bf16x8*)(fb + O_BC + l0 * RS + 64 * k);
+            for (int k = 0; k <= kmax; ++k) { const bf16x8 mf = *(const LAS bf16x8*)(fb + O_M + l0 * RS + 64 * k);
 #pragma unroll
                 for (int pt = 0; pt < 4; ++pt) yacc[pt] = __builtin_amdgcn_mfma_f32_16x16x32_bf16(*(const LAS bf16x8*)(fb + O_XST + 16 * pt * RS + 64 * k), mf, yacc[pt], 0, 0, 0); }
-            const unsigned voZ = (unsigned)(fr * NPAD + C_SZ + h * 64 + 4 * fq) * 2u;
             const unsigned voY = (unsigned)(fr * 2048 + h * 64 + 4 * fq) * 2u, voS = (unsigned)(fr * 32 + h) * 4u;
             float ss = 0.f;
 #pragma unroll
             for (int pt = 0; pt < 4; ++pt) {
-                const u32x2 zr = ldg<u32x2>(PROJ, (R0 + l0) * (size_t)(NPAD * 2) + 32 * pt, voZ);
+                const u32x2 zr = zcur[pt];
                 const float g0 = yacc[pt][0] * silu(bflo(zr[0])), g1 = yacc[pt][1] * silu(bfhi(zr[0])), g2 = yacc[pt][2] * silu(bflo(zr[1])), g3 = yacc[pt][3] * silu(bfhi(zr[1]));
                 ss += (g0 * g0 + g1 * g1) + (g2 * g2 + g3 * g3);
                 u32x2 o; o.x = pk2(g0, g1); o.y = pk2(g2, g3);
@@ -804,15 +865,18 @@
 }
 
 #ifndef P3_SUB
-#define P3_SUB 31
+#define P3_SUB 63
 #endif
 #ifndef REP_SUB
-#define REP_SUB 31
+#define REP_SUB 63
 #endif
+__device__ __forceinline__ void p3_ssd_prompt(const Args& a, LAS unsigned char* lds) {
+    for (int it = blockIdx.x; it < 256; it += gridDim.x) { const int xcd = it & 7, slot = it >> 3, pair = xcd * 4 + (slot >> 3); ssd_prompt_item(a, lds, pair >> 2, (pair & 3) * 8 + (slot & 7)); }
+}
 __device__ __forceinline__ void p3_mixers(const Args& a, LAS unsigned char* lds, const int sub) {
     const int tid = threadIdx.x, lane = tid & 63, wid = __builtin_amdgcn_readfirstlane(tid >> 6);
     const int G = gridDim.x, bx = blockIdx.x;
-    if (sub & 1) for (int it = bx; it < 256; it += G) { const int xcd = it & 7, slot = it >> 3, pair = xcd * 4 + (slot >> 3); ssd_prompt_item(a, lds, pair >> 2, (pair & 3) * 8 + (slot & 7)); }
+    if (sub & 32) ssd_bc_prepass(a, lds);
     if (sub & 2) for (int it = bx; it < 256; it += G) lru_prompt_item(a, lds, it >> 5, (it >> 1) & 15, it & 1);
     if (sub & 4) for (int it = bx; it < NB_S * NHEAD; it += G) ssd_sample_item(a, lds, it >> 5, it & 31);
     const int gw = bx * 8 + wid, NGW = G * 8;
@@ -937,7 +1001,8 @@
         __syncthreads(); p3_mixers(args, lds, REP_SUB);
 #endif
     } SEAM(3);
-    if (IN(4)) for (int rp = 0; rp < NREP(4); ++rp) {
+    if (IN(4)) { for (int rp = 0; rp < NREP(4); ++rp) p3_ssd_prompt(args, lds); } SEAM(4);
+    if (IN(5)) for (int rp = 0; rp < NREP(5); ++rp) {
         p4_sample(args, lds);
         pg8::StaticOrder S; S.init(MP, 1024, G, (int)blockIdx.x);
         { pg8::Gemm g{(const pg8::bf16_t*)(args.ws + WS_YLRU), (const pg8::bf16_t*)(args.ws + WS_WLRU), MP, 1024, 1024};
@@ -947,15 +1012,15 @@
         { pg8::Gemm g{(const pg8::bf16_t*)(args.ws + WS_YSSD), (const pg8::bf16_t*)(args.ws + WS_WSSD), MP, 1024, 2048};
           EpiMerge E{(bf16_t*)(args.ws + WS_H), (const bf16_t*)(args.ws + WS_TBUF), (const bf16_t*)(args.ws + WS_PROJ), (const float*)(args.ws + WS_SSQ)};
           pg8::gemm_phase<EpiMerge, pg8::StaticOrder, true, true>(lds, g, S, E); }
-    } SEAM(4);
-    if (IN(5)) for (int rp = 0; rp < NREP(5); ++rp) {
+    } SEAM(5);
+    if (IN(6)) for (int rp = 0; rp < NREP(6); ++rp) {
         p5_sample(args, lds);
         pg8::Gemm g{(const pg8::bf16_t*)(args.ws + WS_H), (const pg8::bf16_t*)(args.ws + WS_WOUT), MP, 1024, 1024};
         pg8::StaticOrder S; S.init(MP, 1024, G, (int)blockIdx.x);
         EpiOut E{args.out, args.in[I_XP], args.in[I_XS], (const float*)(args.ws + WS_MOD)};
         pg8::gemm_phase<EpiOut, pg8::StaticOrder, true, true>(lds, g, S, E);
-    } SEAM(5);
-    if (IN(6)) { p6_layernorm(args); }
+    } SEAM(6);
+    if (IN(7)) { p6_layernorm(args); }
 #undef IN
 #undef SEAM
 }
```

Measured after the change: 978.5 us. -6.3%, faster.
